# Performance work log

Hardware: AMD Instinct MI355X
Metric: run time of the kernel (lower is better)

The kernel has to match this reference:

```python
"""Hybrid causal decoder trunk: 4 layers with Hymba-style parallel head groups.

Each layer: RMSNorm -> one combined input projection whose columns are split among
three token mixers (dilated sliding-window attention, MoBA block-sparse attention,
NSA native sparse attention) -> concatenation of all head outputs -> one output
projection -> residual add; then RMSNorm -> gated ConvFFN (causal depthwise conv,
width 3) -> residual add. One T5 relative-position bias table is shared by all layers.
A final RMSNorm is applied.

Inputs:  x (BATCH, SEQ, D_MODEL) float32 plus learned parameters (see setup_inputs).
Output:  (BATCH, SEQ, D_MODEL).
"""
import math
import jax, jax.numpy as jnp
from jax import lax

D_MODEL = 2048
BATCH = 2
SEQ = 8192
DEPTH = 4

HEAD_DIM = 64
Q_CHUNK = 128
A_CONFIGS = ((128, 1), (512, 4), (2048, 16))
N_A_GROUPS = len(A_CONFIGS)
A_HEADS_PER_GROUP = 4
A_HEADS = N_A_GROUPS * A_HEADS_PER_GROUP
A_BLOCK = 128
B_HEADS = 8
MOBA_BLOCK = 256
MOBA_TOPK = 3
C_KV_HEADS = 3
C_GROUP = 4
C_HEADS = C_KV_HEADS * C_GROUP
CMP_STRIDE = 16
CMP_LEN = 2 * CMP_STRIDE
CMP_HIDDEN = 128
SLC_BLOCK = 64
SLC_TOPN = 16
WIN = 512
FORCE_SCORE = 1e9
N_HEADS = A_HEADS + B_HEADS + C_HEADS
MIX_WIDTH = N_HEADS * HEAD_DIM
A_WIDTH = 3 * A_HEADS * HEAD_DIM
B_WIDTH = 3 * B_HEADS * HEAD_DIM
C_Q_WIDTH = C_HEADS * HEAD_DIM
C_KV_WIDTH = 6 * C_KV_HEADS * HEAD_DIM
C_GATE_WIDTH = 3 * C_HEADS
IN_WIDTH = A_WIDTH + B_WIDTH + C_Q_WIDTH + C_KV_WIDTH + C_GATE_WIDTH
D_FF = 5632
CONV_WIDTH = 3
N_BUCKETS = 32
T5_MAX_DIST = 2048
EPS = 1e-6
NEG = -1e30
Q_SCALE = HEAD_DIM ** -0.5


def rmsnorm(x, g):
    x32 = x.astype(jnp.float32)
    y = x32 * lax.rsqrt(jnp.mean(x32 * x32, axis=-1, keepdims=True) + EPS)
    return (y * g.astype(jnp.float32)).astype(x.dtype)


def t5_bucket(dist):
    """Causal T5 bucket of distance t - s (negative distances map to bucket 0; masked anyway)."""
    n = jnp.maximum(dist, 0)
    max_exact = N_BUCKETS // 2
    nf = jnp.maximum(n, 1).astype(jnp.float32)
    large = max_exact + (jnp.log(nf / max_exact) / math.log(T5_MAX_DIST / max_exact)
                         * (N_BUCKETS - max_exact)).astype(jnp.int32)
    large = jnp.minimum(large, N_BUCKETS - 1)
    return jnp.where(n < max_exact, n, large)


def masked_softmax(s, mask):
    """Softmax over the last axis in float32; returns probabilities and log-sum-exp."""
    s32 = jnp.where(mask, s.astype(jnp.float32), NEG)
    m = jnp.max(s32, axis=-1, keepdims=True)
    e = jnp.where(mask, jnp.exp(s32 - m), 0.0)
    den = jnp.sum(e, axis=-1, keepdims=True)
    p = e / jnp.maximum(den, 1e-30)
    lse = m[..., 0] + jnp.log(jnp.maximum(den[..., 0], 1e-30))
    return p, lse


def dilated_group(q, k, v, window, dilation, tbl):
    """q,k,v: (B,S,H,dh); query t attends t, t-d, ..., t-window. Keys gathered by stride
    (residue classes mod d), then banded blocks inside each class."""
    B, S, H, dh = q.shape
    L = S // dilation
    nq = -(-L // A_BLOCK)
    Lp = nq * A_BLOCK
    nback = window // dilation

    def to_class(t):
        t = t.reshape(B, L, dilation, H, dh).transpose(0, 2, 3, 1, 4)
        return jnp.pad(t, ((0, 0), (0, 0), (0, 0), (0, Lp - L), (0, 0)))

    def band(t):
        tp = jnp.pad(t, ((0, 0), (0, 0), (0, 0), (A_BLOCK, 0), (0, 0)))
        prev = tp[:, :, :, :Lp].reshape(B, dilation, H, nq, A_BLOCK, dh)
        cur = t.reshape(B, dilation, H, nq, A_BLOCK, dh)
        return jnp.concatenate([prev, cur], axis=4)

    qb = to_class(q).reshape(B, dilation, H, nq, A_BLOCK, dh)
    kb = band(to_class(k))
    vb = band(to_class(v))
    a = jnp.arange(A_BLOCK)[:, None]
    bk = jnp.arange(2 * A_BLOCK)[None, :]
    rel = a + A_BLOCK - bk
    key_idx = jnp.arange(nq)[:, None, None] * A_BLOCK - A_BLOCK + bk[None]
    mask = (rel >= 0)[None] & (rel <= nback)[None] & (key_idx >= 0)
    bias = tbl[:, t5_bucket(rel * dilation)]
    s = jnp.einsum('bdhnqe,bdhnke->bdhnqk', qb, kb) + bias[:, None]
    p, lse = masked_softmax(s, mask)
    o = jnp.einsum('bdhnqk,bdhnke->bdhnqe', p.astype(v.dtype), vb)
    o = o.reshape(B, dilation, H, Lp, dh)[:, :, :, :L].transpose(0, 3, 1, 2, 4).reshape(B, S, H, dh)
    lse = lse.reshape(B, dilation, H, Lp)[:, :, :, :L].transpose(0, 3, 1, 2).reshape(B, S, H)
    return o, lse


def dilated_mixer(pA, tbl_a):
    """pA: (B,S,groups,3,Hg,dh). Group outputs are weighted by their share of the softmax
    denominators (per head slot) and concatenated."""
    B, S = pA.shape[:2]
    outs, lses = [], []
    for g, (w, d) in enumerate(A_CONFIGS):
        o, lse = dilated_group(pA[:, :, g, 0] * Q_SCALE, pA[:, :, g, 1], pA[:, :, g, 2], w, d,
                               tbl_a[g * A_HEADS_PER_GROUP:(g + 1) * A_HEADS_PER_GROUP])
        outs.append(o)
        lses.append(lse)
    alpha = jax.nn.softmax(jnp.stack(lses, axis=2), axis=2)
    o = jnp.stack(outs, axis=2) * alpha[..., None].astype(outs[0].dtype)
    return o.reshape(B, S, A_HEADS * HEAD_DIM)


def moba_mixer(q, k, v, tbl):
    """q,k,v: (B,S,H,dh). Each query: top-3 fully-past blocks by q.mean(k_block) + own block."""
    B, S, H, dh = q.shape
    q, k, v = (t.transpose(0, 2, 1, 3) for t in (q, k, v))
    nb = -(-S // MOBA_BLOCK)
    Sp = nb * MOBA_BLOCK
    kp = jnp.pad(k, ((0, 0), (0, 0), (0, Sp - S), (0, 0)))
    vp = jnp.pad(v, ((0, 0), (0, 0), (0, Sp - S), (0, 0)))
    kb = kp.reshape(B, H, nb, MOBA_BLOCK, dh)
    vb = vp.reshape(B, H, nb, MOBA_BLOCK, dh)
    kmean = jnp.mean(kb.astype(jnp.float32), axis=3).astype(k.dtype)
    topk = min(MOBA_TOPK, nb)
    ar_b = jnp.arange(B)[:, None, None, None]
    ar_h = jnp.arange(H)[None, :, None, None]
    blk_off = jnp.arange(MOBA_BLOCK)

    def chunk(c):
        start = c * Q_CHUNK
        t = start + jnp.arange(Q_CHUNK)
        ob = start // MOBA_BLOCK
        qc = lax.dynamic_slice_in_dim(q, start, Q_CHUNK, axis=2)
        gate = jnp.einsum('bhqe,bhne->bhqn', qc, kmean).astype(jnp.float32)
        past = jnp.arange(nb) < ob
        gate = jnp.where(past, gate, NEG)
        _, idx = lax.top_k(gate, topk)
        sel_ok = idx < ob
        ks = kb[ar_b, ar_h, idx].reshape(B, H, Q_CHUNK, topk * MOBA_BLOCK, dh)
        vs = vb[ar_b, ar_h, idx].reshape(B, H, Q_CHUNK, topk * MOBA_BLOCK, dh)
        pos_s = (idx[..., None] * MOBA_BLOCK + blk_off).reshape(B, H, Q_CHUNK, topk * MOBA_BLOCK)
        mask_s = jnp.repeat(sel_ok, MOBA_BLOCK, axis=-1)
        ko = lax.dynamic_slice_in_dim(kp, ob * MOBA_BLOCK, MOBA_BLOCK, axis=2)
        vo = lax.dynamic_slice_in_dim(vp, ob * MOBA_BLOCK, MOBA_BLOCK, axis=2)
        pos_o = ob * MOBA_BLOCK + blk_off
        mask_o = jnp.broadcast_to(pos_o[None, :] <= t[:, None], (B, H, Q_CHUNK, MOBA_BLOCK))
        s_s = (jnp.einsum('bhqe,bhqke->bhqk', qc, ks)
               + tbl[ar_h, t5_bucket(t[None, None, :, None] - pos_s)])
        s_o = (jnp.einsum('bhqe,bhke->bhqk', qc, ko)
               + tbl[:, t5_bucket(t[:, None] - pos_o[None, :])][None])
        p, _ = masked_softmax(jnp.concatenate([s_s, s_o], -1), jnp.concatenate([mask_s, mask_o], -1))
        p = p.astype(v.dtype)
        n_sel = topk * MOBA_BLOCK
        return (jnp.einsum('bhqk,bhqke->bhqe', p[..., :n_sel], vs)
                + jnp.einsum('bhqk,bhke->bhqe', p[..., n_sel:], vo))

    outs = lax.map(chunk, jnp.arange(S // Q_CHUNK))
    return outs.transpose(1, 0, 3, 2, 4).reshape(B, S, H * dh)


def nsa_mixer(q, kvC, gates, cmp_w1, cmp_w2, cmp_pe, tbl):
    """q: (B,S,HC,dh); kvC: (B,S,6,KV,dh) = k/v of cmp, slc, win branches; gates: (B,S,HC,3)."""
    B, S, _, dh = q.shape
    KV, G = C_KV_HEADS, C_GROUP
    q = q.reshape(B, S, KV, G, dh).transpose(0, 2, 3, 1, 4)
    k_cmp, v_cmp, k_slc, v_slc, k_win, v_win = (kvC[:, :, i].transpose(0, 2, 1, 3) for i in range(6))
    gates = gates.reshape(B, S, KV, G, 3).transpose(0, 2, 3, 1, 4)
    n_cmp = S // CMP_STRIDE - 1
    n_slc = S // SLC_BLOCK
    n_sel = min(SLC_TOPN, n_slc)

    def compress(t, w1, w2, pe):
        sub = t.reshape(B, KV, S // CMP_STRIDE, CMP_STRIDE, dh)
        blocks = jnp.concatenate([sub[:, :, :-1], sub[:, :, 1:]], axis=3) + pe
        return jax.nn.gelu(blocks.reshape(B, KV, n_cmp, CMP_LEN * dh) @ w1) @ w2

    kc = compress(k_cmp, cmp_w1[0], cmp_w2[0], cmp_pe[0])
    vc = compress(v_cmp, cmp_w1[1], cmp_w2[1], cmp_pe[1])
    cmp_end = jnp.arange(n_cmp) * CMP_STRIDE + CMP_LEN - 1
    ci = jnp.arange(n_cmp)[:, None] * CMP_STRIDE
    sj = jnp.arange(n_slc)[None, :] * SLC_BLOCK
    overlap = ((ci < sj + SLC_BLOCK) & (ci + CMP_LEN > sj)).astype(jnp.float32)
    ksb = k_slc.reshape(B, KV, n_slc, SLC_BLOCK, dh)
    vsb = v_slc.reshape(B, KV, n_slc, SLC_BLOCK, dh)
    kwp = jnp.pad(k_win, ((0, 0), (0, 0), (WIN, 0), (0, 0)))
    vwp = jnp.pad(v_win, ((0, 0), (0, 0), (WIN, 0), (0, 0)))
    tbl_kgn = tbl.reshape(KV, G, N_BUCKETS)
    tbl_kng = tbl_kgn.transpose(0, 2, 1)
    ar_b = jnp.arange(B)[:, None, None, None]
    ar_kv = jnp.arange(KV)[None, :, None, None]
    slc_off = jnp.arange(SLC_BLOCK)
    jj = jnp.arange(n_slc)[None, :]

    def chunk(c):
        start = c * Q_CHUNK
        t = start + jnp.arange(Q_CHUNK)
        qc = lax.dynamic_slice_in_dim(q, start, Q_CHUNK, axis=3)
        s_c = jnp.einsum('bkgqe,bkne->bkgqn', qc, kc)
        p_c, _ = masked_softmax(s_c, cmp_end[None, :] <= t[:, None])
        o_c = jnp.einsum('bkgqn,bkne->bkgqe', p_c.astype(v_cmp.dtype), vc)
        imp = jnp.einsum('bkgqn,nj->bkqj', p_c, overlap)
        own = (t // SLC_BLOCK)[:, None]
        valid = jj <= own
        forced = (jj == 0) | (jj == own) | (jj == own - 1)
        score = jnp.where(valid, jnp.where(forced, FORCE_SCORE, imp), -1.0)
        _, idx = lax.top_k(score, n_sel)
        ks = ksb[ar_b, ar_kv, idx].reshape(B, KV, Q_CHUNK, n_sel * SLC_BLOCK, dh)
        vs = vsb[ar_b, ar_kv, idx].reshape(B, KV, Q_CHUNK, n_sel * SLC_BLOCK, dh)
        pos = (idx[..., None] * SLC_BLOCK + slc_off).reshape(B, KV, Q_CHUNK, n_sel * SLC_BLOCK)
        dist = t[None, None, :, None] - pos
        bias_s = tbl_kng[ar_kv, t5_bucket(dist)].transpose(0, 1, 4, 2, 3)
        s_s = jnp.einsum('bkgqe,bkqse->bkgqs', qc, ks) + bias_s
        p_s, _ = masked_softmax(s_s, (dist >= 0)[:, :, None])
        o_s = jnp.einsum('bkgqs,bkqse->bkgqe', p_s.astype(v_slc.dtype), vs)
        kw = lax.dynamic_slice_in_dim(kwp, start, Q_CHUNK + WIN, axis=2)
        vw = lax.dynamic_slice_in_dim(vwp, start, Q_CHUNK + WIN, axis=2)
        pos_w = start - WIN + jnp.arange(Q_CHUNK + WIN)
        dist_w = t[:, None] - pos_w[None, :]
        mask_w = (dist_w >= 0) & (dist_w < WIN) & (pos_w[None, :] >= 0)
        s_w = jnp.einsum('bkgqe,bkse->bkgqs', qc, kw) + tbl_kgn[:, :, t5_bucket(dist_w)]
        p_w, _ = masked_softmax(s_w, mask_w)
        o_w = jnp.einsum('bkgqs,bkse->bkgqe', p_w.astype(v_win.dtype), vw)
        g = lax.dynamic_slice_in_dim(gates, start, Q_CHUNK, axis=3).astype(o_c.dtype)
        return g[..., 0:1] * o_c + g[..., 1:2] * o_s + g[..., 2:3] * o_w

    outs = lax.map(chunk, jnp.arange(S // Q_CHUNK))
    return outs.transpose(1, 0, 4, 2, 3, 5).reshape(B, S, C_HEADS * dh)


def conv_ffn(h, w_up, conv_w, conv_b, w_down):
    S = h.shape[1]
    u = h @ w_up
    up = jnp.pad(u, ((0, 0), (CONV_WIDTH - 1, 0), (0, 0)))
    acc = conv_b
    for j in range(CONV_WIDTH):
        acc = acc + conv_w[j] * up[:, CONV_WIDTH - 1 - j:CONV_WIDTH - 1 - j + S]
    a, g = jnp.split(acc, 2, axis=-1)
    return (jax.nn.silu(g) * a) @ w_down


def setup_inputs(seed: int = 0) -> dict:
    key = jax.random.key(seed)
    ks = jax.random.split(key, 14)
    nrm = jax.random.normal
    f32 = jnp.float32
    return {
        "x": nrm(ks[0], (BATCH, SEQ, D_MODEL), f32),
        "rel_table": 0.5 * nrm(ks[1], (N_HEADS, N_BUCKETS), f32),
        "w_in": nrm(ks[2], (DEPTH, D_MODEL, IN_WIDTH), f32) * D_MODEL ** -0.5,
        "w_out": nrm(ks[3], (DEPTH, MIX_WIDTH, D_MODEL), f32) * MIX_WIDTH ** -0.5,
        "cmp_w1": nrm(ks[4], (DEPTH, 2, CMP_LEN * HEAD_DIM, CMP_HIDDEN), f32) * (CMP_LEN * HEAD_DIM) ** -0.5,
        "cmp_w2": nrm(ks[5], (DEPTH, 2, CMP_HIDDEN, HEAD_DIM), f32) * CMP_HIDDEN ** -0.5,
        "cmp_pe": 0.5 * nrm(ks[6], (DEPTH, 2, CMP_LEN, HEAD_DIM), f32),
        "norm_attn": 1.0 + 0.05 * nrm(ks[7], (DEPTH, D_MODEL), f32),
        "norm_mlp": 1.0 + 0.05 * nrm(ks[8], (DEPTH, D_MODEL), f32),
        "w_up": nrm(ks[9], (DEPTH, D_MODEL, 2 * D_FF), f32) * D_MODEL ** -0.5,
        "conv_w": nrm(ks[10], (DEPTH, CONV_WIDTH, 2 * D_FF), f32) * CONV_WIDTH ** -0.5,
        "conv_b": 0.02 * nrm(ks[11], (DEPTH, 2 * D_FF), f32),
        "w_down": nrm(ks[12], (DEPTH, D_FF, D_MODEL), f32) * D_FF ** -0.5,
        "norm_final": 1.0 + 0.05 * nrm(ks[13], (D_MODEL,), f32),
    }


def reference(x, rel_table, w_in, w_out, cmp_w1, cmp_w2, cmp_pe, norm_attn, norm_mlp,
              w_up, conv_w, conv_b, w_down, norm_final):
    B, S, _ = x.shape
    tbl_a = rel_table[:A_HEADS]
    tbl_b = rel_table[A_HEADS:A_HEADS + B_HEADS]
    tbl_c = rel_table[A_HEADS + B_HEADS:]
    for l in range(DEPTH):
        h = rmsnorm(x, norm_attn[l])
        proj = h @ w_in[l]
        pA = proj[..., :A_WIDTH].reshape(B, S, N_A_GROUPS, 3, A_HEADS_PER_GROUP, HEAD_DIM)
        pB = proj[..., A_WIDTH:A_WIDTH + B_WIDTH].reshape(B, S, 3, B_HEADS, HEAD_DIM)
        pC = proj[..., A_WIDTH + B_WIDTH:]
        o_a = dilated_mixer(pA, tbl_a)
        o_b = moba_mixer(pB[:, :, 0] * Q_SCALE, pB[:, :, 1], pB[:, :, 2], tbl_b)
        q_c = pC[..., :C_Q_WIDTH].reshape(B, S, C_HEADS, HEAD_DIM) * Q_SCALE
        kv_c = pC[..., C_Q_WIDTH:C_Q_WIDTH + C_KV_WIDTH].reshape(B, S, 6, C_KV_HEADS, HEAD_DIM)
        g_c = jax.nn.sigmoid(pC[..., C_Q_WIDTH + C_KV_WIDTH:].reshape(B, S, C_HEADS, 3))
        o_c = nsa_mixer(q_c, kv_c, g_c, cmp_w1[l], cmp_w2[l], cmp_pe[l], tbl_c)
        x = x + jnp.concatenate([o_a, o_b, o_c], axis=-1) @ w_out[l]
        h = rmsnorm(x, norm_mlp[l])
        x = x + conv_ffn(h, w_up[l], conv_w[l], conv_b[l], w_down[l])
    return rmsnorm(x, norm_final)
```

## Files before the change

kernel.hip:

```cpp
#include <hip/hip_runtime.h>
#include <hip/hip_cooperative_groups.h>
#include <cstdio>
#include <cstdint>
namespace cg = cooperative_groups;
namespace pg8 {
#define PG8_LAS __attribute__((address_space(3)))
typedef unsigned short bf16_t;
typedef short bf16x8 __attribute__((ext_vector_type(8)));
typedef float f32x4 __attribute__((ext_vector_type(4)));
typedef unsigned u32x4 __attribute__((ext_vector_type(4)));
constexpr int BM = 256, BK = 64, HALF = 128, HTB = HALF * BK * 2  , STAGE_BYTES = 8 * HTB, NXCD = 8, WGM = 8;

__host__ __device__ __forceinline__ int lds_byte(int r, int c) { const int st = (r >> 4) * 2 + (c >> 5), rr = r & 15, cc = c & 31, ob = rr * 64 + cc * 2; return st * 1024 + (ob ^ (((ob >> 9) & 1) << 5)); }
__host__ __device__ __forceinline__ void stage_rc(int b, int& R, int& C) { const int st = b / 1024, sb = b % 1024, swz = sb ^ (((sb >> 9) & 1) << 5); R = (st >> 1) * 16 + swz / 64; C = (st & 1) * 32 + (swz % 64) / 2; }
__host__ __device__ __forceinline__ int perm32(int rho) { const int n = rho >> 4, i = rho & 15; return 8 * (i >> 2) + 4 * n + (i & 3); }

struct Unit { int pm, pn; };
struct Gemm { const bf16_t* A; const bf16_t* Bt; int M, N, K; };

struct StaticOrder {
    int nM, nN, nwg, G, c;
    __host__ __device__ void init(int M, int N, int G_, int c_) { nM = M / BM; nN = N / BM; nwg = nM * nN; G = G_; c = c_; }
    __host__ __device__ bool next(int i, Unit& u) const {
        const long L = (long)i * G + c; if (L >= nwg) return false;
        int wgid = (int)L; { const int q = nwg / NXCD, r = nwg % NXCD, xcd = wgid % NXCD, off = wgid / NXCD; wgid = (xcd < r ? xcd * (q + 1) : r * (q + 1) + (xcd - r) * q) + off; }
        const int nig = WGM * nN, gid = wgid / nig, fm = gid * WGM, gsz = (nM - fm) < WGM ? (nM - fm) : WGM;
        u.pm = fm + ((wgid % nig) % gsz); u.pn = (wgid % nig) / gsz; return true;
    }
    __device__ __forceinline__ void a_ready(const Unit&) const {}
    __device__ __forceinline__ void done(const Unit&) const {}
};
typedef float f32x2 __attribute__((ext_vector_type(2)));
typedef __bf16 bf16x2_pk __attribute__((ext_vector_type(2)));
__device__ __forceinline__ unsigned cvt_pk_bf16(float lo, float hi) { f32x2 v = {lo, hi}; bf16x2_pk b = __builtin_convertvector(v, bf16x2_pk); return __builtin_bit_cast(unsigned, b); }
__device__ __forceinline__ float row_rstd(const float* ssp, int row) {
    const f32x4* p = (const f32x4*)(ssp + (size_t)row * 32); float s = 0.f;
#pragma unroll
    for (int i = 0; i < 8; ++i) { const f32x4 v = p[i]; s += (v[0] + v[1]) + (v[2] + v[3]); }
    return 1.0f / sqrtf(s * (1.0f / 2048.0f) + 1e-6f);
}
struct EpiScaleBf16 {
    static constexpr bool PERM = true, AFTER_DRAIN = false;
    bf16_t* O; int ldc; const float* ssp;
    __device__ __forceinline__ void operator()(const f32x4 (&acc)[2][2][4][2], const Unit& u, int wr, int wc, int fr, int fq) const {
        const int row0 = u.pm * BM + wr * 64 + fr; const int col0 = u.pn * BM + wc * 32 + 8 * fq;
#pragma unroll
        for (int ai = 0; ai < 2; ++ai)
#pragma unroll
            for (int m = 0; m < 4; ++m) { const int row = row0 + ai * HALF + m * 16; const float rs = row_rstd(ssp, row); bf16_t* rowp = O + (size_t)row * ldc + col0;
#pragma unroll
                for (int bj = 0; bj < 2; ++bj) { const f32x4 v0 = acc[ai][bj][m][0] * rs, v1 = acc[ai][bj][m][1] * rs; u32x4 w;
                    w.x = cvt_pk_bf16(v0[0], v0[1]); w.y = cvt_pk_bf16(v0[2], v0[3]); w.z = cvt_pk_bf16(v1[0], v1[1]); w.w = cvt_pk_bf16(v1[2], v1[3]);
                    *(u32x4*)(rowp + bj * HALF) = w; }
                asm volatile("" ::: "memory"); }
    }
};
struct EpiResid {
    static constexpr bool PERM = false, AFTER_DRAIN = false;
    const float* base; float* X; bf16_t* XB; float* ssp;
    __device__ __forceinline__ void operator()(const f32x4 (&acc)[2][2][4][2], const Unit& u, int wr, int wc, int fr, int fq) const {
        typedef unsigned u32x2v __attribute__((ext_vector_type(2)));
        const int row0 = u.pm * BM + wr * 64 + fr; const int col0 = u.pn * BM + wc * 32 + 4 * fq;
#pragma unroll
        for (int ai = 0; ai < 2; ++ai)
#pragma unroll
            for (int m = 0; m < 4; ++m) { const int row = row0 + ai * HALF + m * 16; const size_t off = (size_t)row * 2048 + col0; float ss = 0.f;
#pragma unroll
                for (int bj = 0; bj < 2; ++bj)
#pragma unroll
                    for (int n = 0; n < 2; ++n) { const size_t o2 = off + bj * HALF + n * 16; const f32x4 v = *(const f32x4*)(base + o2) + acc[ai][bj][m][n];
                        *(f32x4*)(X + o2) = v; u32x2v w; w.x = cvt_pk_bf16(v[0], v[1]); w.y = cvt_pk_bf16(v[2], v[3]); *(u32x2v*)(XB + o2) = w;
                        ss += (v[0] * v[0] + v[1] * v[1]) + (v[2] * v[2] + v[3] * v[3]); }
                ss += __shfl_xor(ss, 16); ss += __shfl_xor(ss, 32);
                if (fq == 0) ssp[(size_t)row * 32 + u.pn * 4 + wc] = ss;
                asm volatile("" ::: "memory"); }
    }
};
template <class Epi, class Sched, bool ALIGN_EPI = false, bool SP2 = false>
__device__ __forceinline__ void gemm_phase(PG8_LAS unsigned char* lds, const Gemm g, const Sched& S, const Epi& E) {
    int tid_ = threadIdx.x; asm volatile("" : "+v"(tid_)); const int tid = tid_, wid = __builtin_amdgcn_readfirstlane(tid >> 6), lane = tid & 63, wr = wid >> 2, wc = wid & 3, fr = lane & 15, fq = lane >> 4;
    const int K = g.K, nt = K / BK;
    unsigned voffA[2], voffB[2];
#pragma unroll
    for (int i = 0; i < 2; ++i) { int R, C; stage_rc(tid * 16 + i * 8192, R, C); const int Rb = Epi::PERM ? ((R & ~31) + perm32(R & 31)) : R;
        voffA[i] = (unsigned)(R * K + C) * 2u; voffB[i] = (unsigned)(Rb * K + C) * 2u; }
    const size_t kstep = (size_t)(BK * 2);
    const size_t hstep = (size_t)HALF * K * 2;
    const size_t tstep = 2 * hstep;
    const unsigned ldsw = (unsigned)wid * 1024u;
    const int aoff = lds_byte(wr * 64 + fr, fq * 8), boff = lds_byte(wc * 32 + fr, fq * 8);
#define PG8_SA(b, h) (((b) * 2 + (h)) * HTB)
#define PG8_SB(b, h) ((4 + (b) * 2 + (h)) * HTB)
#define PG8_STAGE(bufoff, gbase, voff) do { _Pragma("unroll") for (int _i = 0; _i < 2; ++_i) \
        __builtin_amdgcn_global_load_lds((const unsigned*)((const char*)(gbase) + (voff)[_i]), (PG8_LAS unsigned*)(lds + (bufoff) + ldsw + _i * 8192), 16, 0, 0); } while (0)
#define PG8_LDA(dst, b, h) do { _Pragma("unroll") for (int m = 0; m < 4; ++m) _Pragma("unroll") for (int k = 0; k < 2; ++k) dst[m][k] = *(const PG8_LAS bf16x8*)(lds + PG8_SA(b, h) + aoff + m * 2048 + k * 1024); } while (0)
#define PG8_LDB(dst, b, h) do { _Pragma("unroll") for (int n = 0; n < 2; ++n) _Pragma("unroll") for (int k = 0; k < 2; ++k) dst[n][k] = *(const PG8_LAS bf16x8*)(lds + PG8_SB(b, h) + boff + n * 2048 + k * 1024); } while (0)
#define PG8_MMA(ai, bj, At, Bt) do { __builtin_amdgcn_s_setprio(1); _Pragma("unroll") for (int m = 0; m < 4; ++m) _Pragma("unroll") for (int n = 0; n < 2; ++n) _Pragma("unroll") for (int k = 0; k < 2; ++k) \
        acc[ai][bj][m][n] = __builtin_amdgcn_mfma_f32_16x16x32_bf16(Bt[n][k], At[m][k], acc[ai][bj][m][n], 0, 0, 0); __builtin_amdgcn_s_setprio(0); } while (0)
#define PG8_WAIT_V(n) asm volatile("s_waitcnt vmcnt(" #n ")" ::: "memory")
#define PG8_WAIT_L(n) asm volatile("s_waitcnt lgkmcnt(" #n ")" ::: "memory")
#define PG8_BAR __builtin_amdgcn_s_barrier()
#define PG8_SCHED __builtin_amdgcn_sched_barrier(0)
    Unit cur, nxt; int ui = 0;
    if (!S.next(0, cur)) return;
    f32x4 acc[2][2][4][2];
#pragma unroll
    for (int a = 0; a < 2; ++a)
#pragma unroll
        for (int b = 0; b < 2; ++b)
#pragma unroll
            for (int m = 0; m < 4; ++m)
#pragma unroll
                for (int n = 0; n < 2; ++n) acc[a][b][m][n] = (f32x4){0.f, 0.f, 0.f, 0.f};
    bf16x8 At[4][2], B0[2][2], B1[2][2];
    const char* cA = (const char*)g.A + (size_t)cur.pm * tstep; const char* cB = (const char*)g.Bt + (size_t)cur.pn * tstep;
    S.a_ready(cur);
    if constexpr (SP2) {
        PG8_STAGE(PG8_SB(0, 0), cB, voffB); PG8_STAGE(PG8_SB(0, 1), cB + hstep, voffB); PG8_STAGE(PG8_SA(0, 0), cA, voffA); PG8_STAGE(PG8_SA(0, 1), cA + hstep, voffA);
        if (wr == 1) PG8_BAR;
        PG8_WAIT_V(2); PG8_BAR;
        PG8_STAGE(PG8_SB(1, 0), cB + kstep, voffB); PG8_STAGE(PG8_SA(1, 0), cA + kstep, voffA); PG8_STAGE(PG8_SB(1, 1), cB + hstep + kstep, voffB);
        PG8_WAIT_V(6); PG8_BAR;
    } else {
        PG8_STAGE(PG8_SB(0, 0), cB, voffB); PG8_STAGE(PG8_SA(0, 0), cA, voffA); PG8_STAGE(PG8_SB(0, 1), cB + hstep, voffB); PG8_STAGE(PG8_SA(0, 1), cA + hstep, voffA);
        if (wr == 1) PG8_BAR;
        PG8_WAIT_V(4); PG8_BAR;
        PG8_STAGE(PG8_SB(1, 0), cB + kstep, voffB); PG8_STAGE(PG8_SA(1, 0), cA + kstep, voffA); PG8_STAGE(PG8_SB(1, 1), cB + hstep + kstep, voffB);
        PG8_WAIT_V(6); PG8_BAR;
    }
    for (;;) {
        const bool has_next = S.next(ui + 1, nxt);
        const char* nA = has_next ? (const char*)g.A + (size_t)nxt.pm * tstep : cA; const char* nB = has_next ? (const char*)g.Bt + (size_t)nxt.pn * tstep : cB;
        for (int t = 0; t < nt; t += 2) {
            const bool last = (t == nt - 2);
            const char* a1 = cA + (size_t)(t + 1) * kstep;
            const char* a2 = last ? nA : cA + (size_t)(t + 2) * kstep; const char* b2 = last ? nB : cB + (size_t)(t + 2) * kstep;
            const char* a3 = a2 + kstep; const char* b3 = b2 + kstep;
            if (last && has_next) S.a_ready(nxt);
            if constexpr (SP2) {
            PG8_LDB(B0, 0, 0); PG8_LDB(B1, 0, 1); PG8_SCHED; PG8_LDA(At, 0, 0); PG8_STAGE(PG8_SA(1, 1), a1 + hstep, voffA);
            PG8_WAIT_V(8); PG8_WAIT_L(0); PG8_BAR; PG8_MMA(0, 0, At, B0); PG8_MMA(0, 1, At, B1); PG8_BAR; PG8_SCHED;
            PG8_LDA(At, 0, 1); PG8_STAGE(PG8_SB(0, 0), b2, voffB); PG8_STAGE(PG8_SB(0, 1), b2 + hstep, voffB); PG8_STAGE(PG8_SA(0, 0), a2, voffA);
            PG8_WAIT_V(8); PG8_WAIT_L(0); PG8_BAR; PG8_MMA(1, 0, At, B0); PG8_MMA(1, 1, At, B1); PG8_BAR; PG8_SCHED;
            PG8_LDB(B0, 1, 0); PG8_LDB(B1, 1, 1); PG8_SCHED; PG8_LDA(At, 1, 0); PG8_STAGE(PG8_SA(0, 1), a2 + hstep, voffA);
            PG8_WAIT_V(8); PG8_WAIT_L(0); PG8_BAR; PG8_MMA(0, 0, At, B0); PG8_MMA(0, 1, At, B1); PG8_BAR; PG8_SCHED;
            PG8_LDA(At, 1, 1); PG8_STAGE(PG8_SB(1, 0), b3, voffB); PG8_STAGE(PG8_SB(1, 1), b3 + hstep, voffB); PG8_STAGE(PG8_SA(1, 0), a3, voffA);
            PG8_WAIT_V(8); PG8_WAIT_L(0); PG8_BAR; PG8_MMA(1, 0, At, B0); PG8_MMA(1, 1, At, B1); PG8_BAR; PG8_SCHED;
            } else {
            PG8_LDB(B0, 0, 0); PG8_SCHED; PG8_LDA(At, 0, 0); PG8_STAGE(PG8_SA(1, 1), a1 + hstep, voffA);
            PG8_WAIT_L(8); PG8_BAR; PG8_WAIT_L(0); PG8_MMA(0, 0, At, B0); PG8_BAR; PG8_SCHED;
            PG8_LDB(B1, 0, 1); PG8_STAGE(PG8_SB(0, 0), b2, voffB);
            PG8_BAR; PG8_WAIT_L(0); PG8_MMA(0, 1, At, B1); PG8_BAR;
            PG8_LDA(At, 0, 1); PG8_STAGE(PG8_SA(0, 0), a2, voffA);
            PG8_BAR; PG8_WAIT_L(0); PG8_MMA(1, 0, At, B0); PG8_BAR; PG8_SCHED;
            PG8_STAGE(PG8_SB(0, 1), b2 + hstep, voffB);
            PG8_WAIT_V(6); PG8_BAR; PG8_MMA(1, 1, At, B1); PG8_BAR;
            PG8_LDB(B0, 1, 0); PG8_SCHED; PG8_LDA(At, 1, 0); PG8_STAGE(PG8_SA(0, 1), a2 + hstep, voffA);
            PG8_WAIT_L(8); PG8_BAR; PG8_WAIT_L(0); PG8_MMA(0, 0, At, B0); PG8_BAR; PG8_SCHED;
            PG8_LDB(B1, 1, 1); PG8_STAGE(PG8_SB(1, 0), b3, voffB);
            PG8_BAR; PG8_WAIT_L(0); PG8_MMA(0, 1, At, B1); PG8_BAR;
            PG8_LDA(At, 1, 1); PG8_STAGE(PG8_SA(1, 0), a3, voffA);
            PG8_BAR; PG8_WAIT_L(0); PG8_MMA(1, 0, At, B0); PG8_BAR; PG8_SCHED;
            PG8_STAGE(PG8_SB(1, 1), b3 + hstep, voffB);
            PG8_WAIT_V(6); PG8_BAR; PG8_MMA(1, 1, At, B1); PG8_BAR;
            }
        }
        if constexpr (ALIGN_EPI) { if (wr == 0) PG8_BAR; }
        if constexpr (!Epi::AFTER_DRAIN) { E(acc, cur, wr, wc, fr, fq); S.done(cur); }
        if (!has_next) break;
#pragma unroll
        for (int a = 0; a < 2; ++a)
#pragma unroll
            for (int b = 0; b < 2; ++b)
#pragma unroll
                for (int m = 0; m < 4; ++m)
#pragma unroll
                    for (int n = 0; n < 2; ++n) acc[a][b][m][n] = (f32x4){0.f, 0.f, 0.f, 0.f};
        cur = nxt; cA = nA; cB = nB; ++ui;
        if constexpr (ALIGN_EPI) { if (wr == 1) PG8_BAR; }
    }
    PG8_WAIT_V(0);
    if constexpr (!ALIGN_EPI) { if (wr == 0) PG8_BAR; }
    PG8_BAR;
    if constexpr (Epi::AFTER_DRAIN) { E.fused(acc, cur, wr, wc, fr, fq, lds, wid, lane); S.done(cur); }
#undef PG8_SA
#undef PG8_SB
#undef PG8_STAGE
#undef PG8_LDA
#undef PG8_LDB
#undef PG8_MMA
#undef PG8_WAIT_V
#undef PG8_WAIT_L
#undef PG8_BAR
#undef PG8_SCHED
}
}

#define GAS __attribute__((address_space(1)))
#define LAS __attribute__((address_space(3)))
typedef unsigned short bf16_t;
typedef short bf16x8 __attribute__((ext_vector_type(8)));
typedef float f32x4 __attribute__((ext_vector_type(4)));
typedef unsigned u32x4 __attribute__((ext_vector_type(4)));
typedef unsigned u32x2 __attribute__((ext_vector_type(2)));
typedef short s16x4 __attribute__((ext_vector_type(4)));

constexpr int BATCH = 2, SEQ = 8192, DM = 2048, DEPTH = 4, MROWS = BATCH * SEQ;
constexpr int INW = 5796, INP = 5888, DFF = 5632, UPW = 2 * DFF;
constexpr int A_OFF = 0, B_OFF = 2304, CQ_OFF = 3840, CKV_OFF = 4608, CG_OFF = 5760;
constexpr int LUTN = 1536;
constexpr float LOG2E = 1.4426950408889634f, LN2 = 0.6931471805599453f;
constexpr int NTHREADS = 512, NWAVES = 8;

constexpr size_t al256(size_t x) { return (x + 255) & ~(size_t)255; }
constexpr size_t WS_CTL = 0, CTL_BYTES = 1u << 20;
constexpr size_t SZ_WIN = (size_t)INP * DM * 2, SZ_WOUT = (size_t)DM * DM * 2, SZ_WUP = (size_t)UPW * DM * 2, SZ_WDN = (size_t)DM * DFF * 2;
constexpr size_t WS_WIN = CTL_BYTES;
constexpr size_t WS_WOUT = WS_WIN + DEPTH * SZ_WIN;
constexpr size_t WS_WUP = WS_WOUT + DEPTH * SZ_WOUT;
constexpr size_t WS_WDN = WS_WUP + DEPTH * SZ_WUP;
constexpr size_t WS_W1T = WS_WDN + DEPTH * SZ_WDN;
constexpr size_t WS_W2T = WS_W1T + (size_t)DEPTH * 2 * 128 * 2048 * 2;
constexpr size_t WS_CPE = WS_W2T + (size_t)DEPTH * 2 * 64 * 128 * 2;
constexpr size_t WS_GLUT = al256(WS_CPE + (size_t)DEPTH * 2 * 128 * 4);
constexpr size_t WS_X = al256(WS_GLUT + (size_t)32 * LUTN * 4);
constexpr size_t WS_XB = WS_X + (size_t)MROWS * DM * 4;
constexpr size_t WS_SSP = WS_XB + (size_t)MROWS * DM * 2;
constexpr size_t WS_R1 = WS_SSP + (size_t)MROWS * 32 * 4;
constexpr size_t WS_PROJ = WS_R1;
constexpr size_t WS_O = WS_R1 + (size_t)MROWS * INP * 2;
constexpr size_t WS_U = WS_R1;
constexpr size_t SZ_R1 = (size_t)MROWS * UPW * 2;
static_assert((size_t)MROWS * INP * 2 + (size_t)MROWS * DM * 2 <= SZ_R1, "overlay");
constexpr size_t WS_ACT = WS_R1 + SZ_R1;
constexpr size_t WS_TOT = WS_ACT + (size_t)MROWS * DFF * 2;
constexpr size_t WS_LSE = WS_TOT + (size_t)MROWS * 768 * 4;
constexpr size_t WS_KC = WS_LSE + (size_t)MROWS * 12 * 4;
constexpr size_t WS_VC = WS_KC + (size_t)BATCH * 3 * 512 * 64 * 2;
constexpr size_t WS_KMEAN = WS_VC + (size_t)BATCH * 3 * 512 * 64 * 2;
constexpr size_t WS_END = WS_KMEAN + (size_t)BATCH * 8 * 32 * 64 * 4;

constexpr int KP = 160;
constexpr int TILE_B = 64 * KP;
constexpr int L_K0 = 0, L_V0 = TILE_B, L_K1 = 2 * TILE_B, L_V1 = 3 * TILE_B;
constexpr int L_LUT = 4 * TILE_B;
constexpr int L_IMP = L_LUT + 4 * LUTN * 4;
constexpr int L_SEL = L_IMP + 65536;
constexpr int L_TL = L_SEL + 2048;
constexpr int L_MISC = L_TL + 2048;
constexpr int L_WUN = L_MISC + 64;
constexpr int LDS_BYTES = 147456;
static_assert(L_MISC + 256 <= LDS_BYTES, "lds map");

struct Params {
    const float* x; const float* rel; const float* w_in; const float* w_out; const float* cmp_w1; const float* cmp_w2; const float* cmp_pe;
    const float* norm_attn; const float* norm_mlp; const float* w_up; const float* conv_w; const float* conv_b; const float* w_down; const float* norm_final;
    float* out; unsigned char* ws;
};

typedef float f32x2_t __attribute__((ext_vector_type(2))); typedef __bf16 bf16x2_t __attribute__((ext_vector_type(2)));
__device__ __forceinline__ unsigned cvtpk(float lo, float hi) { f32x2_t v = {lo, hi}; bf16x2_t b = __builtin_convertvector(v, bf16x2_t); return __builtin_bit_cast(unsigned, b); }
__device__ __forceinline__ float bf2f(unsigned short b) { return __uint_as_float(((unsigned)b) << 16); }
__device__ __forceinline__ float bflo(unsigned w) { return __uint_as_float(w << 16); }
__device__ __forceinline__ float bfhi(unsigned w) { return __uint_as_float(w & 0xffff0000u); }
__device__ __forceinline__ float fexp2(float x) { return __builtin_amdgcn_exp2f(x); }
__device__ __forceinline__ void lds_wait() { asm volatile("s_waitcnt lgkmcnt(0)" ::: "memory"); }
__device__ __forceinline__ s16x4 tr_read(const LAS unsigned char* p) { return __builtin_bit_cast(s16x4, __builtin_amdgcn_ds_read_tr16_b64_v4i16((LAS s16x4*)p)); }
__device__ __forceinline__ f32x4 mfma16(bf16x8 a, bf16x8 b, f32x4 c) { return __builtin_amdgcn_mfma_f32_16x16x32_bf16(a, b, c, 0, 0, 0); }

__device__ __forceinline__ int t5_bucket(int n) {
    if (n < 16) return n < 0 ? 0 : n;
    int b = 16;
    b += n >= 22; b += n >= 30; b += n >= 40; b += n >= 54; b += n >= 73; b += n >= 99; b += n >= 134; b += n >= 182;
    b += n >= 246; b += n >= 332; b += n >= 450; b += n >= 609; b += n >= 825; b += n >= 1117; b += n >= 1513;
    return b;
}
__device__ __forceinline__ bool is_qcol(int n) { return (n < 2304) ? ((n % 768) < 256) : ((n < 2816) || (n >= 3840 && n < 4608)); }

template <int MODE>
__device__ __forceinline__ void p0_item(const float* W, int K, int Nsrc, bf16_t* WT, const float* kscale, LAS float* scr, int kb, int nb, int lane) {
    const int k0 = 64 * kb, n0 = 32 * nb;
    const int nd = n0 + (lane & 31);
    int sc = nd; float cs = 1.f; bool ok = true;
    if (MODE == 0) { ok = nd < INW; if (is_qcol(nd)) cs = 0.125f; }
    if (MODE == 2) { const int pn = nd >> 8, r = nd & 255; sc = (r >= 128 ? DFF : 0) + 128 * pn + (r & 127); }
#pragma unroll 8
    for (int i = 0; i < 32; ++i) { const int kk = 2 * i + (lane >> 5); float v = 0.f;
        if (ok) { v = W[(size_t)(k0 + kk) * Nsrc + sc] * cs; if (MODE != 1) v *= kscale[k0 + kk]; }
        scr[kk * 33 + (lane & 31)] = v; }
    lds_wait();
    const int c = lane & 7;
#pragma unroll
    for (int j = 0; j < 4; ++j) { const int n = (lane >> 3) + 8 * j; const LAS float* s = scr + (8 * c) * 33 + n;
        u32x4 o; o.x = cvtpk(s[0 * 33], s[1 * 33]); o.y = cvtpk(s[2 * 33], s[3 * 33]); o.z = cvtpk(s[4 * 33], s[5 * 33]); o.w = cvtpk(s[6 * 33], s[7 * 33]);
        *(u32x4*)(WT + (size_t)(n0 + n) * K + k0 + 8 * c) = o; }
    lds_wait();
}

__device__ __forceinline__ void p0_prologue(const Params& P, LAS unsigned char* lds, int tid, int lane, int wave) {
    unsigned char* ws = P.ws;
    LAS float* scr = (LAS float*)(lds + wave * 16384);
    const int G = gridDim.x, gw = blockIdx.x * NWAVES + wave, NGW = G * NWAVES;
    constexpr int I_IN = 32 * (INP / 32), I_OUT = 32 * 64, I_UP = 32 * (UPW / 32), I_DN = (DFF / 64) * 64, I_W1 = 2 * 32 * 4, I_W2 = 2 * 2 * 2;
    constexpr int I_LAYER = I_IN + I_OUT + I_UP + I_DN + I_W1 + I_W2;
    for (int it = gw; it < DEPTH * I_LAYER; it += NGW) {
        const int l = it / I_LAYER; int r = it % I_LAYER;
        if (r < I_IN) { p0_item<0>(P.w_in + (size_t)l * DM * INW, DM, INW, (bf16_t*)(ws + WS_WIN + l * SZ_WIN), P.norm_attn + l * DM, scr, r / (INP / 32), r % (INP / 32), lane); continue; } r -= I_IN;
        if (r < I_OUT) { p0_item<1>(P.w_out + (size_t)l * DM * DM, DM, DM, (bf16_t*)(ws + WS_WOUT + l * SZ_WOUT), nullptr, scr, r / 64, r % 64, lane); continue; } r -= I_OUT;
        if (r < I_UP) { p0_item<2>(P.w_up + (size_t)l * DM * UPW, DM, UPW, (bf16_t*)(ws + WS_WUP + l * SZ_WUP), P.norm_mlp + l * DM, scr, r / (UPW / 32), r % (UPW / 32), lane); continue; } r -= I_UP;
        if (r < I_DN) { p0_item<1>(P.w_down + (size_t)l * DFF * DM, DFF, DM, (bf16_t*)(ws + WS_WDN + l * SZ_WDN), nullptr, scr, r / 64, r % 64, lane); continue; } r -= I_DN;
        if (r < I_W1) { const int i = r / 128, rr = r % 128; p0_item<1>(P.cmp_w1 + (size_t)(l * 2 + i) * 2048 * 128, 2048, 128, (bf16_t*)(ws + WS_W1T) + (size_t)(l * 2 + i) * 128 * 2048, nullptr, scr, rr / 4, rr % 4, lane); continue; } r -= I_W1;
        { const int i = r / 4, rr = r % 4; p0_item<1>(P.cmp_w2 + (size_t)(l * 2 + i) * 128 * 64, 128, 64, (bf16_t*)(ws + WS_W2T) + (size_t)(l * 2 + i) * 64 * 128, nullptr, scr, rr / 2, rr % 2, lane); }
    }
    for (int m = gw; m < MROWS; m += NGW) {
        const f32x4* xr = (const f32x4*)(P.x + (size_t)m * DM) + lane; float s = 0.f;
        u32x2* ob = (u32x2*)((bf16_t*)(ws + WS_XB) + (size_t)m * DM) + lane;
#pragma unroll
        for (int j = 0; j < 8; ++j) { const f32x4 v = xr[64 * j]; s += (v[0] * v[0] + v[1] * v[1]) + (v[2] * v[2] + v[3] * v[3]); u32x2 w; w.x = cvtpk(v[0], v[1]); w.y = cvtpk(v[2], v[3]); ob[64 * j] = w; }
#pragma unroll
        for (int o = 1; o < 64; o <<= 1) s += __shfl_xor(s, o);
        if (lane < 32) ((float*)(ws + WS_SSP))[(size_t)m * 32 + lane] = (lane == 0) ? s : 0.f;
    }
    for (int i = blockIdx.x * NTHREADS + tid; i < 32 * LUTN; i += G * NTHREADS) { const int h = i / LUTN, n = i % LUTN; ((float*)(ws + WS_GLUT))[i] = P.rel[h * 32 + t5_bucket(n)] * LOG2E; }
    if (blockIdx.x < DEPTH * 2) {
        __syncthreads();
        const int li = blockIdx.x, kp = tid >> 7, hid = tid & 127; const float* pe = P.cmp_pe + (size_t)li * 2048; const float* w1 = P.cmp_w1 + (size_t)li * 2048 * 128;
        float s = 0.f;
#pragma unroll 8
        for (int k = kp * 512; k < kp * 512 + 512; ++k) s += pe[k] * w1[(size_t)k * 128 + hid];
        LAS float* red = (LAS float*)lds; red[tid] = s; __syncthreads();
        if (tid < 128) ((float*)(ws + WS_CPE))[li * 128 + tid] = (red[tid] + red[tid + 128]) + (red[tid + 256] + red[tid + 384]);
        __syncthreads();
    }
}

struct Src { const bf16_t* kb; const bf16_t* vb; int stride; int dil; int roff; };

template <int QG, int MODE>
__device__ __forceinline__ void flash_run(LAS unsigned char* lds, const Src S, const int ntiles, const bf16x8 (&qf)[QG][2], f32x4 (&o)[QG][4], float (&m)[QG], float (&l)[QG],
                                          const int qc, const int qcw_min, const int qcw_max, const int maxrel, const LAS unsigned* selp, const LAS unsigned* wunp,
                                          const float (&invl)[QG], LAS float* impw, const bool imp_acc, const int lutslot, const int lane, const int tid) {
    const LAS int* tl = (const LAS int*)(lds + L_TL);
    const LAS float* lut = (const LAS float*)(lds + L_LUT) + lutslot * LUTN;
    const int srow = tid >> 3, sch = tid & 7;
    const int g = lane >> 4, i16 = lane & 15;
    u32x4 kreg = {0, 0, 0, 0}, vreg = {0, 0, 0, 0};
    float carryB = 0.f;
#define FL_ISSUE(i) do { int c_ = tl[2 * (i)] + srow; c_ = c_ < 0 ? 0 : c_; const size_t off_ = (size_t)(c_ * S.dil + S.roff) * S.stride + sch * 8; \
        kreg = *(const u32x4*)(S.kb + off_); if (!(MODE & 2)) vreg = *(const u32x4*)(S.vb + off_); } while (0)
#define FL_COMMIT(b) do { *(LAS u32x4*)(lds + ((b) ? L_K1 : L_K0) + srow * KP + sch * 16) = kreg; if (!(MODE & 2)) *(LAS u32x4*)(lds + ((b) ? L_V1 : L_V0) + srow * KP + sch * 16) = vreg; } while (0)
    __syncthreads();
    if (ntiles > 0) { FL_ISSUE(0); FL_COMMIT(0); }
    __syncthreads();
    for (int i = 0; i < ntiles; ++i) {
        if (i + 1 < ntiles) FL_ISSUE(i + 1);
        const int k0 = tl[2 * i], tag = tl[2 * i + 1];
        bool skip = (k0 > qcw_max) || (maxrel != 0x7fffffff && k0 + 63 < qcw_min - maxrel);
        if (tag >= 0) { const unsigned w = wunp[tag >> 5]; if (!((w >> (tag & 31)) & 1u)) skip = true; }
        if (MODE & 4) skip = false;
        if (!skip) {
            const LAS unsigned char* Ks = lds + ((i & 1) ? L_K1 : L_K0);
            const LAS unsigned char* Vs = lds + ((i & 1) ? L_V1 : L_V0);
            bool allowed = true;
            if (tag >= 0) { const unsigned w = selp[tag >> 5]; allowed = ((w >> (tag & 31)) & 1u) != 0u; }
            bf16x8 kf[4][2];
#pragma unroll
            for (int kt = 0; kt < 4; ++kt)
#pragma unroll
                for (int ks = 0; ks < 2; ++ks) kf[kt][ks] = *(const LAS bf16x8*)(Ks + (16 * kt + i16) * KP + ks * 64 + g * 16);
            float impA[4] = {0.f, 0.f, 0.f, 0.f}, impB[4] = {0.f, 0.f, 0.f, 0.f};
#pragma unroll
            for (int qg = 0; qg < QG; ++qg) {
                f32x4 s[4];
#pragma unroll
                for (int kt = 0; kt < 4; ++kt) { s[kt] = (f32x4){0.f, 0.f, 0.f, 0.f};
#pragma unroll
                    for (int ks = 0; ks < 2; ++ks) s[kt] = mfma16(kf[kt][ks], qf[qg][ks], s[kt]); }
                float mx = -1e30f;
#pragma unroll
                for (int kt = 0; kt < 4; ++kt)
#pragma unroll
                    for (int r = 0; r < 4; ++r) { const int kc = k0 + 16 * kt + 4 * g + r; const int rel = qc - kc;
                        const bool ok = allowed && ((unsigned)rel <= (unsigned)maxrel) && (kc >= 0);
                        float sc = s[kt][r] * LOG2E;
                        if (MODE & 1) { unsigned di = (unsigned)(rel * S.dil); di = di < (unsigned)(LUTN - 1) ? di : (unsigned)(LUTN - 1); sc += lut[qg * LUTN + di]; }
                        sc = ok ? sc : -1e30f; s[kt][r] = sc; mx = fmaxf(mx, sc); }
                mx = fmaxf(mx, __shfl_xor(mx, 16)); mx = fmaxf(mx, __shfl_xor(mx, 32));
                const float mnew = fmaxf(m[qg], mx); const float alpha = fexp2(m[qg] - mnew); m[qg] = mnew;
                float rs = 0.f;
#pragma unroll
                for (int kt = 0; kt < 4; ++kt)
#pragma unroll
                    for (int r = 0; r < 4; ++r) { const float p = (s[kt][r] > -5e29f) ? fexp2(s[kt][r] - mnew) : 0.f; s[kt][r] = p; rs += p; }
                rs += __shfl_xor(rs, 16); rs += __shfl_xor(rs, 32);
                l[qg] = l[qg] * alpha + rs;
                if (MODE & 4) {
#pragma unroll
                    for (int kt = 0; kt < 4; ++kt) { impA[kt] += ((s[kt][0] + s[kt][1]) + (s[kt][2] + s[kt][3])) * invl[qg]; impB[kt] += s[kt][3] * invl[qg]; }
                }
                if (!(MODE & 2)) {
#pragma unroll
                    for (int dt = 0; dt < 4; ++dt) o[qg][dt] = o[qg][dt] * alpha;
                    bf16x8 pf[2];
#pragma unroll
                    for (int s2 = 0; s2 < 2; ++s2) { u32x4 w; w.x = cvtpk(s[2 * s2][0], s[2 * s2][1]); w.y = cvtpk(s[2 * s2][2], s[2 * s2][3]); w.z = cvtpk(s[2 * s2 + 1][0], s[2 * s2 + 1][1]); w.w = cvtpk(s[2 * s2 + 1][2], s[2 * s2 + 1][3]);
                        pf[s2] = __builtin_bit_cast(bf16x8, w); }
#pragma unroll
                    for (int dt = 0; dt < 4; ++dt)
#pragma unroll
                        for (int s2 = 0; s2 < 2; ++s2) { const LAS unsigned char* vp = Vs + (32 * s2 + 4 * g + (i16 >> 2)) * KP + (16 * dt + 4 * (i16 & 3)) * 2;
                            const s16x4 lo = tr_read(vp), hi = tr_read(vp + 16 * KP);
                            const bf16x8 vf = {lo[0], lo[1], lo[2], lo[3], hi[0], hi[1], hi[2], hi[3]};
                            o[qg][dt] = mfma16(vf, pf[s2], o[qg][dt]); }
                }
                if (QG > 1) asm volatile("" ::: "memory");
            }
            if (MODE & 4) {
                const int srcl = (lane + 48) & 63;
#pragma unroll
                for (int kt = 0; kt < 4; ++kt) { const float pb = (kt == 0) ? carryB : impB[kt == 0 ? 0 : kt - 1];
                    const float x0 = __shfl(pb, srcl), x1 = __shfl(impB[kt], srcl); const float add = (g == 0) ? x0 : x1;
                    const int J = 4 * ((k0 >> 4) + kt) + g; const float prevv = imp_acc ? impw[i16 * 128 + J] : 0.f; impw[i16 * 128 + J] = prevv + impA[kt] + add; }
                carryB = impB[3];
            }
        }
        if (i + 1 < ntiles) FL_COMMIT((i + 1) & 1);
        __syncthreads();
    }
#undef FL_ISSUE
#undef FL_COMMIT
}

template <int QG> __device__ __forceinline__ void flash_init(f32x4 (&o)[QG][4], float (&m)[QG], float (&l)[QG]) {
#pragma unroll
    for (int q = 0; q < QG; ++q) { m[q] = -1e30f; l[q] = 0.f;
#pragma unroll
        for (int d = 0; d < 4; ++d) o[q][d] = (f32x4){0.f, 0.f, 0.f, 0.f}; }
}
__device__ __forceinline__ void load_lut(LAS unsigned char* lds, const float* glut, int head, int slot, int tid) {
    LAS float* lut = (LAS float*)(lds + L_LUT) + slot * LUTN; const float* src = glut + (size_t)head * LUTN;
    for (int i = tid; i < LUTN; i += NTHREADS) lut[i] = src[i];
}
__device__ __forceinline__ int next_unit(unsigned* ctr, LAS unsigned char* lds, int tid) {
    LAS int* slot = (LAS int*)(lds + L_MISC);
    __syncthreads();
    if (tid == 0) *slot = (int)atomicAdd(ctr, 1u);
    __syncthreads();
    return *slot;
}

__device__ __forceinline__ void unit_mixA(const Params& P, LAS unsigned char* lds, int uid, int tid, int lane, int wave) {
    unsigned char* ws = P.ws; const bf16_t* proj = (const bf16_t*)(ws + WS_PROJ);
    const int b = uid / 768; int rem = uid % 768; const int gi = rem / 256; rem %= 256; const int hs = rem / 64, idx = rem % 64;
    const int d = gi == 0 ? 1 : (gi == 1 ? 4 : 16); const int rc = idx % d, nb = idx / d;
    const int g = lane >> 4, i16 = lane & 15;
    load_lut(lds, (const float*)(ws + WS_GLUT), gi * 4 + hs, 0, tid);
    const int ntiles = nb == 0 ? 2 : 4;
    if (tid < 4) { LAS int* tl = (LAS int*)(lds + L_TL); const int i = tid + (nb == 0 ? 2 : 0); if (i < 4) { tl[2 * tid] = nb * 128 - 128 + 64 * i; tl[2 * tid + 1] = -1; } }
    const int qi = nb * 128 + 16 * wave + i16; const int tok = qi * d + rc; const size_t row = (size_t)b * SEQ + tok;
    const int colq = A_OFF + gi * 768 + hs * 64;
    bf16x8 qf[1][2];
#pragma unroll
    for (int ks = 0; ks < 2; ++ks) qf[0][ks] = *(const bf16x8*)(proj + row * INP + colq + ks * 32 + g * 8);
    f32x4 o[1][4]; float m[1], l[1]; flash_init<1>(o, m, l);
    const float il[1] = {0.f};
    Src S{proj + (size_t)b * SEQ * INP + colq + 256, proj + (size_t)b * SEQ * INP + colq + 512, INP, d, rc};
    flash_run<1, 1>(lds, S, ntiles, qf, o, m, l, qi, nb * 128 + 16 * wave, nb * 128 + 16 * wave + 15, 128, nullptr, nullptr, il, nullptr, false, 0, lane, tid);
    const float inv = l[0] > 0.f ? 1.f / l[0] : 0.f;
    bf16_t* O = (bf16_t*)(ws + WS_O) + row * 2048 + gi * 256 + hs * 64;
#pragma unroll
    for (int dt = 0; dt < 4; ++dt) { u32x2 w; w.x = cvtpk(o[0][dt][0] * inv, o[0][dt][1] * inv); w.y = cvtpk(o[0][dt][2] * inv, o[0][dt][3] * inv); *(u32x2*)(O + 16 * dt + 4 * g) = w; }
    if (g == 0) ((float*)(ws + WS_LSE))[row * 12 + gi * 4 + hs] = (m[0] + __log2f(fmaxf(l[0], 1e-30f))) * LN2;
}

__device__ __forceinline__ void unit_moba(const Params& P, LAS unsigned char* lds, int b, int h, int c, int tid, int lane, int wave) {
    unsigned char* ws = P.ws; const bf16_t* proj = (const bf16_t*)(ws + WS_PROJ);
    const int g = lane >> 4, i16 = lane & 15;
    const int t0 = c * 128, ob = t0 >> 8;
    load_lut(lds, (const float*)(ws + WS_GLUT), 12 + h, 0, tid);
    LAS float* km = (LAS float*)(lds + L_IMP);
    { const float* src = (const float*)(ws + WS_KMEAN) + (size_t)(b * 8 + h) * 2048; for (int i = tid; i < 2048; i += NTHREADS) km[i] = src[i]; }
    LAS unsigned* misc = (LAS unsigned*)(lds + L_MISC);
    if (tid == 0) misc[1] = 0u;
    __syncthreads();
    const int tok = t0 + 16 * wave + i16; const size_t row = (size_t)b * SEQ + tok;
    const int colq = B_OFF + h * 64;
    bf16x8 qf[1][2];
#pragma unroll
    for (int ks = 0; ks < 2; ++ks) qf[0][ks] = *(const bf16x8*)(proj + row * INP + colq + ks * 32 + g * 8);
    unsigned sel = 0u;
    if (ob > 0) {
        float gt[8];
#pragma unroll
        for (int k = 0; k < 8; ++k) gt[k] = 0.f;
#pragma unroll 1
        for (int dc = 0; dc < 8; ++dc) { const u32x4 qw = *(const u32x4*)(proj + row * INP + colq + dc * 8);
            const float q0 = bflo(qw.x), q1 = bfhi(qw.x), q2 = bflo(qw.y), q3 = bfhi(qw.y), q4 = bflo(qw.z), q5 = bfhi(qw.z), q6 = bflo(qw.w), q7 = bfhi(qw.w);
#pragma unroll
            for (int k = 0; k < 8; ++k) { const LAS f32x4* kr = (const LAS f32x4*)(km + (8 * g + k) * 64 + dc * 8); const f32x4 a = kr[0], bq = kr[1];
                gt[k] += (q0 * a[0] + q1 * a[1]) + (q2 * a[2] + q3 * a[3]) + (q4 * bq[0] + q5 * bq[1]) + (q6 * bq[2] + q7 * bq[3]); } }
#pragma unroll
        for (int k = 0; k < 8; ++k) if (8 * g + k >= ob) gt[k] = -INFINITY;
#pragma unroll
        for (int it = 0; it < 3; ++it) {
            float best = -INFINITY; int bi = 99;
#pragma unroll
            for (int k = 0; k < 8; ++k) if (gt[k] > best) { best = gt[k]; bi = 8 * g + k; }
#pragma unroll
            for (int off = 16; off <= 32; off <<= 1) { const float ob_ = __shfl_xor(best, off); const int oi = __shfl_xor(bi, off); if (ob_ > best || (ob_ == best && oi < bi)) { best = ob_; bi = oi; } }
            if (bi < 32) { sel |= 1u << bi;
#pragma unroll
                for (int k = 0; k < 8; ++k) if (8 * g + k == bi) gt[k] = -INFINITY; }
        }
    }
    unsigned wu = sel;
#pragma unroll
    for (int off = 1; off < 16; off <<= 1) wu |= (unsigned)__shfl_xor((int)wu, off);
    wu = (unsigned)__builtin_amdgcn_readfirstlane((int)wu);
    LAS unsigned* selS = (LAS unsigned*)(lds + L_SEL); LAS unsigned* wunS = (LAS unsigned*)(lds + L_WUN) + wave * 4;
    if (g == 0) selS[(16 * wave + i16) * 4] = sel;
    if (lane == 0) wunS[0] = wu;
    __syncthreads();
    unsigned um = 0u;
#pragma unroll
    for (int w8 = 0; w8 < 8; ++w8) um |= ((const LAS unsigned*)(lds + L_WUN))[w8 * 4];
    if (tid == 0) { LAS int* tl = (LAS int*)(lds + L_TL); int n = 0;
        for (int blk = 0; blk < ob; ++blk) if ((um >> blk) & 1u) for (int s4 = 0; s4 < 4; ++s4) { tl[2 * n] = blk * 256 + 64 * s4; tl[2 * n + 1] = blk; ++n; }
        for (int k0 = ob * 256; k0 < t0 + 128; k0 += 64) { tl[2 * n] = k0; tl[2 * n + 1] = -1; ++n; }
        misc[2] = (unsigned)n; }
    __syncthreads();
    const int ntiles = (int)misc[2];
    f32x4 o[1][4]; float m[1], l[1]; flash_init<1>(o, m, l);
    const float il[1] = {0.f};
    Src S{proj + (size_t)b * SEQ * INP + colq + 512, proj + (size_t)b * SEQ * INP + colq + 1024, INP, 1, 0};
    flash_run<1, 1>(lds, S, ntiles, qf, o, m, l, tok, t0 + 16 * wave, t0 + 16 * wave + 15, 0x7fffffff, selS + (16 * wave + i16) * 4, wunS, il, nullptr, false, 0, lane, tid);
    const float inv = l[0] > 0.f ? 1.f / l[0] : 0.f;
    bf16_t* O = (bf16_t*)(ws + WS_O) + row * 2048 + 768 + h * 64;
#pragma unroll
    for (int dt = 0; dt < 4; ++dt) { u32x2 w; w.x = cvtpk(o[0][dt][0] * inv, o[0][dt][1] * inv); w.y = cvtpk(o[0][dt][2] * inv, o[0][dt][3] * inv); *(u32x2*)(O + 16 * dt + 4 * g) = w; }
}

__device__ __forceinline__ float sigmoidf_(float x) { return 1.f / (1.f + __expf(-x)); }
__device__ __forceinline__ void unit_nsa(const Params& P, LAS unsigned char* lds, int b, int kv, int c, int tid, int lane, int wave) {
    unsigned char* ws = P.ws; const bf16_t* proj = (const bf16_t*)(ws + WS_PROJ);
    const int g = lane >> 4, i16 = lane & 15;
    const int t0 = c * 128;
    const int tok = t0 + 16 * wave + i16; const size_t row = (size_t)b * SEQ + tok;
    for (int q = 0; q < 4; ++q) load_lut(lds, (const float*)(ws + WS_GLUT), 20 + kv * 4 + q, q, tid);
    LAS int* tl = (LAS int*)(lds + L_TL);
    LAS unsigned* misc = (LAS unsigned*)(lds + L_MISC);
    LAS unsigned* selS = (LAS unsigned*)(lds + L_SEL);
    LAS float* impw = (LAS float*)(lds + L_IMP) + wave * 2048;
    const int ntc = ((t0 + 96) >> 4) / 64 + 1;
    if (tid < ntc) { tl[2 * tid] = 64 * tid; tl[2 * tid + 1] = -1; }
    if (tid < 4) misc[4 + tid] = 0u;
    LAS unsigned* wunS = (LAS unsigned*)(lds + L_WUN) + wave * 4;
    float* tot = (float*)(ws + WS_TOT) + row * 768 + (kv * 4) * 64;
    const bf16_t* gatep = proj + row * INP + CG_OFF + (kv * 4) * 3;
    const int qcc = (tok - 31) >> 4;
    const int qcw0 = (t0 + 16 * wave - 31) >> 4, qcw1 = (t0 + 16 * wave + 15 - 31) >> 4;
#pragma unroll 1
    for (int hp = 0; hp < 2; ++hp) {
        bf16x8 qf[2][2];
#pragma unroll
        for (int q = 0; q < 2; ++q)
#pragma unroll
            for (int ks = 0; ks < 2; ++ks) qf[q][ks] = *(const bf16x8*)(proj + row * INP + CQ_OFF + (kv * 4 + hp * 2 + q) * 64 + ks * 32 + g * 8);
        f32x4 o[2][4]; float m[2], l[2]; flash_init<2>(o, m, l);
        float il[2] = {0.f, 0.f};
#ifdef NSA_CMP_FAKEKV
        Src S{proj + (size_t)b * SEQ * INP + CKV_OFF + 4 * 192 + kv * 64, proj + (size_t)b * SEQ * INP + CKV_OFF + 5 * 192 + kv * 64, INP, 1, 0};
#else
        Src S{(const bf16_t*)(ws + WS_KC) + (size_t)(b * 3 + kv) * 512 * 64, (const bf16_t*)(ws + WS_VC) + (size_t)(b * 3 + kv) * 512 * 64, 64, 1, 0};
#endif
#ifdef NSA_CMP_SINGLE
        flash_run<2, 0>(lds, S, ntc, qf, o, m, l, qcc, qcw0, qcw1, 0x7fffffff, nullptr, nullptr, il, nullptr, false, 0, lane, tid);
#pragma unroll
        for (int q = 0; q < 2; ++q) il[q] = l[q] > 0.f ? 1.f / l[q] : 0.f;
        (void)impw;
#elif !defined(NSA_NO_CMP)
        flash_run<2, 2>(lds, S, ntc, qf, o, m, l, qcc, qcw0, qcw1, 0x7fffffff, nullptr, nullptr, il, nullptr, false, 0, lane, tid);
#pragma unroll
        for (int q = 0; q < 2; ++q) { il[q] = l[q] > 0.f ? 1.f / l[q] : 0.f; l[q] = 0.f; }
        flash_run<2, 4>(lds, S, ntc, qf, o, m, l, qcc, qcw0, qcw1, 0x7fffffff, nullptr, nullptr, il, impw, hp != 0, 0, lane, tid);
#else
        (void)S; (void)impw;
#endif
#pragma unroll
        for (int q = 0; q < 2; ++q) { const float gt = sigmoidf_(bf2f(gatep[(hp * 2 + q) * 3 + 0])); const float sc = il[q] * gt;
#pragma unroll
            for (int dt = 0; dt < 4; ++dt) *(f32x4*)(tot + (hp * 2 + q) * 64 + 16 * dt + 4 * g) = o[q][dt] * sc; }
    }
#ifndef NSA_NO_TOPK
    lds_wait();
    unsigned wun0 = 0u, wun1 = 0u, wun2 = 0u, wun3 = 0u;
#pragma unroll 1
    for (int q = 0; q < 16; ++q) {
        const int t = t0 + 16 * wave + q, own = t >> 6;
        const int ncand = own - 2 > 0 ? own - 2 : 0; const int nforced = own >= 2 ? 3 : own + 1; const int K = 16 - nforced;
        const int j0 = lane, j1 = lane + 64;
        const bool c0 = (j0 >= 1) && (j0 <= own - 2), c1 = (j1 <= own - 2);
        const unsigned k0 = c0 ? (__float_as_uint(impw[q * 128 + j0]) + 1u) : 0u, k1 = c1 ? (__float_as_uint(impw[q * 128 + j1]) + 1u) : 0u;
        bool s0 = c0, s1 = c1;
        if (ncand > K) {
            unsigned T = 0u;
            for (int bit = 31; bit >= 0; --bit) { const unsigned Tn = T | (1u << bit);
                const int cnt = __popcll(__ballot(k0 >= Tn)) + __popcll(__ballot(k1 >= Tn)); if (cnt >= K) T = Tn; }
            const bool g0 = k0 > T, g1 = k1 > T; const int ng = __popcll(__ballot(g0)) + __popcll(__ballot(g1)); const int need = K - ng;
            const unsigned long long e0 = __ballot(k0 == T), e1 = __ballot(k1 == T); const unsigned long long lt = (1ull << lane) - 1ull;
            const int r0 = __popcll(e0 & lt), r1 = __popcll(e0) + __popcll(e1 & lt);
            s0 = g0 || (k0 == T && r0 < need); s1 = g1 || (k1 == T && r1 < need);
        }
        s0 = s0 || (j0 == 0) || (j0 == own) || (j0 == own - 1); s1 = s1 || (j1 == own) || (j1 == own - 1);
        const unsigned long long m0 = __ballot(s0), m1 = __ballot(s1);
        const unsigned w0 = (unsigned)m0, w1 = (unsigned)(m0 >> 32), w2 = (unsigned)m1, w3 = (unsigned)(m1 >> 32);
        if (lane == 0) { selS[(16 * wave + q) * 4 + 0] = w0; selS[(16 * wave + q) * 4 + 1] = w1; selS[(16 * wave + q) * 4 + 2] = w2; selS[(16 * wave + q) * 4 + 3] = w3; }
        wun0 |= w0; wun1 |= w1; wun2 |= w2; wun3 |= w3;
    }
    if (lane == 0) { wunS[0] = wun0; wunS[1] = wun1; wunS[2] = wun2; wunS[3] = wun3; }
    __syncthreads();
    if (tid < 4) { unsigned u_ = 0u; for (int w8 = 0; w8 < 8; ++w8) u_ |= ((const LAS unsigned*)(lds + L_WUN))[w8 * 4 + tid]; misc[4 + tid] = u_; }
    __syncthreads();
    const LAS unsigned* selp = selS + (16 * wave + i16) * 4;
    const int ownmax = (t0 + 127) >> 6;
    if (tid == 0) { int n = 0; for (int j = 0; j <= ownmax; ++j) if ((misc[4 + (j >> 5)] >> (j & 31)) & 1u) { tl[2 * n] = 64 * j; tl[2 * n + 1] = j; ++n; } misc[2] = (unsigned)n; }
    __syncthreads();
    const int nts = (int)misc[2];
#else
    const int ownmax = (t0 + 127) >> 6; const int nts = 0; const LAS unsigned* selp = nullptr; (void)selS; (void)wunS;
#endif
    const int kfirst = t0 - 512 > 0 ? t0 - 512 : 0; const int ntw = (t0 + 128 - kfirst) / 64;
#pragma unroll 1
    for (int hp = 0; hp < 2; ++hp) {
        bf16x8 qf[2][2];
#pragma unroll
        for (int q = 0; q < 2; ++q)
#pragma unroll
            for (int ks = 0; ks < 2; ++ks) qf[q][ks] = *(const bf16x8*)(proj + row * INP + CQ_OFF + (kv * 4 + hp * 2 + q) * 64 + ks * 32 + g * 8);
        f32x4 o[2][4]; float m[2], l[2];
        const float il[2] = {0.f, 0.f};
        __syncthreads();
        if (tid == 0) { int n = 0; for (int j = 0; j <= ownmax; ++j) if ((misc[4 + (j >> 5)] >> (j & 31)) & 1u) { tl[2 * n] = 64 * j; tl[2 * n + 1] = j; ++n; } }
#ifndef NSA_NO_SLC
        { flash_init<2>(o, m, l);
          Src S{proj + (size_t)b * SEQ * INP + CKV_OFF + 2 * 192 + kv * 64, proj + (size_t)b * SEQ * INP + CKV_OFF + 3 * 192 + kv * 64, INP, 1, 0};
          flash_run<2, 1>(lds, S, nts, qf, o, m, l, tok, t0 + 16 * wave, t0 + 16 * wave + 15, 0x7fffffff, selp, wunS, il, nullptr, false, hp * 2, lane, tid);
#pragma unroll
          for (int q = 0; q < 2; ++q) { const float gt = sigmoidf_(bf2f(gatep[(hp * 2 + q) * 3 + 1])); const float sc = (l[q] > 0.f ? 1.f / l[q] : 0.f) * gt;
#pragma unroll
              for (int dt = 0; dt < 4; ++dt) { float* tp = tot + (hp * 2 + q) * 64 + 16 * dt + 4 * g; *(f32x4*)tp = *(const f32x4*)tp + o[q][dt] * sc; } }
        }
#endif
        if (tid < ntw) { tl[2 * tid] = kfirst + 64 * tid; tl[2 * tid + 1] = -1; }
        { flash_init<2>(o, m, l);
          Src S{proj + (size_t)b * SEQ * INP + CKV_OFF + 4 * 192 + kv * 64, proj + (size_t)b * SEQ * INP + CKV_OFF + 5 * 192 + kv * 64, INP, 1, 0};
#ifndef NSA_NO_WIN
          flash_run<2, 1>(lds, S, ntw, qf, o, m, l, tok, t0 + 16 * wave, t0 + 16 * wave + 15, 511, nullptr, nullptr, il, nullptr, false, hp * 2, lane, tid);
#else
          (void)S;
#endif
          bf16_t* O = (bf16_t*)(ws + WS_O) + row * 2048 + 1280 + (kv * 4) * 64;
#pragma unroll
          for (int q = 0; q < 2; ++q) { const float gt = sigmoidf_(bf2f(gatep[(hp * 2 + q) * 3 + 2])); const float sc = (l[q] > 0.f ? 1.f / l[q] : 0.f) * gt;
#pragma unroll
              for (int dt = 0; dt < 4; ++dt) { const f32x4 v = *(const f32x4*)(tot + (hp * 2 + q) * 64 + 16 * dt + 4 * g) + o[q][dt] * sc;
                  u32x2 w; w.x = cvtpk(v[0], v[1]); w.y = cvtpk(v[2], v[3]); *(u32x2*)(O + (hp * 2 + q) * 64 + 16 * dt + 4 * g) = w; } }
        }
    }
}

__device__ __forceinline__ float gelu_tanh(float x) { const float u = 0.7978845608028654f * (x + 0.044715f * x * x * x); const float e = __expf(2.f * u); const float th = 1.f - 2.f / (1.f + e); return 0.5f * x * (1.f + th); }
__device__ __forceinline__ void item_compress(const Params& P, int layer, int it, int lane) {
    unsigned char* ws = P.ws; const bf16_t* proj = (const bf16_t*)(ws + WS_PROJ);
    const int nt = it & 31; int r = it >> 5; const int which = r & 1; r >>= 1; const int kv = r % 3, b = r / 3;
    const int g = lane >> 4, i16 = lane & 15;
    int n = 16 * nt + i16; const int nld = n > 510 ? 510 : n;
    const bf16_t* w1t = (const bf16_t*)(ws + WS_W1T) + (size_t)(layer * 2 + which) * 128 * 2048;
    const bf16_t* w2t = (const bf16_t*)(ws + WS_W2T) + (size_t)(layer * 2 + which) * 64 * 128;
    const float* cpe = (const float*)(ws + WS_CPE) + (layer * 2 + which) * 128;
    const bf16_t* src = proj + ((size_t)b * SEQ + 16 * nld) * INP + CKV_OFF + which * 192 + kv * 64 + 8 * g;
    f32x4 acc[8];
#pragma unroll
    for (int h = 0; h < 8; ++h) acc[h] = (f32x4){0.f, 0.f, 0.f, 0.f};
    for (int ks = 0; ks < 64; ++ks) {
        const bf16x8 bfrag = *(const bf16x8*)(src + (size_t)(ks >> 1) * INP + (ks & 1) * 32);
#pragma unroll
        for (int h = 0; h < 8; ++h) { const bf16x8 af = *(const bf16x8*)(w1t + (size_t)(16 * h + i16) * 2048 + 32 * ks + 8 * g); acc[h] = mfma16(af, bfrag, acc[h]); }
    }
    bf16x8 pf[4];
#pragma unroll
    for (int s = 0; s < 4; ++s) { float hv[8];
#pragma unroll
        for (int r2 = 0; r2 < 4; ++r2) { hv[r2] = gelu_tanh(acc[2 * s][r2] + cpe[32 * s + 4 * g + r2]); hv[4 + r2] = gelu_tanh(acc[2 * s + 1][r2] + cpe[32 * s + 16 + 4 * g + r2]); }
        u32x4 w; w.x = cvtpk(hv[0], hv[1]); w.y = cvtpk(hv[2], hv[3]); w.z = cvtpk(hv[4], hv[5]); w.w = cvtpk(hv[6], hv[7]); pf[s] = __builtin_bit_cast(bf16x8, w); }
    bf16_t* dst = (bf16_t*)(ws + (which ? WS_VC : WS_KC)) + ((size_t)(b * 3 + kv) * 512 + n) * 64;
#pragma unroll
    for (int et = 0; et < 4; ++et) { f32x4 oc = {0.f, 0.f, 0.f, 0.f};
#pragma unroll
        for (int s = 0; s < 4; ++s) { const bf16_t* wp = w2t + (size_t)(16 * et + i16) * 128 + 32 * s + 4 * g; const u32x2 lo = *(const u32x2*)wp, hi = *(const u32x2*)(wp + 16);
            u32x4 w; w.x = lo.x; w.y = lo.y; w.z = hi.x; w.w = hi.y; oc = mfma16(__builtin_bit_cast(bf16x8, w), pf[s], oc); }
#ifdef PROBE_CLAMP
#pragma unroll
        for (int r2 = 0; r2 < 4; ++r2) oc[r2] = fminf(fmaxf(oc[r2], -100.f), 100.f);
#endif
        u32x2 w; w.x = cvtpk(oc[0], oc[1]); w.y = cvtpk(oc[2], oc[3]); *(u32x2*)(dst + 16 * et + 4 * g) = w; }
}
__device__ __forceinline__ void item_kmean(const Params& P, int it, int lane) {
    unsigned char* ws = P.ws; const bf16_t* proj = (const bf16_t*)(ws + WS_PROJ);
    const int blk = it & 31, h = (it >> 5) & 7, b = it >> 8;
    const bf16_t* src = proj + ((size_t)b * SEQ + blk * 256) * INP + B_OFF + 512 + h * 64 + lane;
    float s = 0.f;
#pragma unroll 8
    for (int r = 0; r < 256; ++r) s += bf2f(src[(size_t)r * INP]);
    ((float*)(ws + WS_KMEAN))[(size_t)it * 64 + lane] = s * (1.f / 256.f);
}
__device__ __forceinline__ void item_combineA(const Params& P, int row, int lane) {
    unsigned char* ws = P.ws; const float* lse = (const float*)(ws + WS_LSE) + (size_t)row * 12; bf16_t* O = (bf16_t*)(ws + WS_O) + (size_t)row * 2048;
#pragma unroll
    for (int k = 0; k < 3; ++k) { const int chunk = lane + 64 * k; const int col = 4 * chunk; const int gi = col >> 8, hs = (col >> 6) & 3;
        const float a0 = lse[hs], a1 = lse[4 + hs], a2 = lse[8 + hs]; const float mx = fmaxf(a0, fmaxf(a1, a2));
        const float e0 = __expf(a0 - mx), e1 = __expf(a1 - mx), e2 = __expf(a2 - mx); const float al = (gi == 0 ? e0 : (gi == 1 ? e1 : e2)) / (e0 + e1 + e2);
        const u32x2 w = *(const u32x2*)(O + col); u32x2 r; r.x = cvtpk(bflo(w.x) * al, bfhi(w.x) * al); r.y = cvtpk(bflo(w.y) * al, bfhi(w.y) * al); *(u32x2*)(O + col) = r; }
}

__device__ __forceinline__ void phase_conv(const Params& P, int layer, int tid) {
    unsigned char* ws = P.ws; const bf16_t* U = (const bf16_t*)(ws + WS_U); bf16_t* ACT = (bf16_t*)(ws + WS_ACT);
    const float* cw = P.conv_w + (size_t)layer * 3 * UPW; const float* cb = P.conv_b + (size_t)layer * UPW;
    constexpr int NCH = DFF / 8, TB = 16, NTB = MROWS / TB;
    for (int it = blockIdx.x * NTHREADS + tid; it < NCH * NTB; it += gridDim.x * NTHREADS) {
        const int ch = it % NCH, tb = it / NCH; const int c = ch * 8; const int ua = 256 * (c >> 7) + (c & 127);
        float wa[3][8], wg[3][8], ba[8], bg[8];
#pragma unroll
        for (int j = 0; j < 3; ++j)
#pragma unroll
            for (int e = 0; e < 8; ++e) { wa[j][e] = cw[(size_t)j * UPW + c + e]; wg[j][e] = cw[(size_t)j * UPW + DFF + c + e]; }
#pragma unroll
        for (int e = 0; e < 8; ++e) { ba[e] = cb[c + e]; bg[e] = cb[DFF + c + e]; }
        const int row0 = tb * TB; const bool first = (row0 % SEQ) == 0;
        float a1[8], a2[8], g1[8], g2[8];
        {
            u32x4 pa1 = {0, 0, 0, 0}, pa2 = {0, 0, 0, 0}, pg1 = {0, 0, 0, 0}, pg2 = {0, 0, 0, 0};
            if (!first) { pa1 = *(const u32x4*)(U + (size_t)(row0 - 1) * UPW + ua); pa2 = *(const u32x4*)(U + (size_t)(row0 - 2) * UPW + ua);
                          pg1 = *(const u32x4*)(U + (size_t)(row0 - 1) * UPW + ua + 128); pg2 = *(const u32x4*)(U + (size_t)(row0 - 2) * UPW + ua + 128); }
#pragma unroll
            for (int e = 0; e < 4; ++e) { a1[2 * e] = bflo(pa1[e]); a1[2 * e + 1] = bfhi(pa1[e]); a2[2 * e] = bflo(pa2[e]); a2[2 * e + 1] = bfhi(pa2[e]);
                                          g1[2 * e] = bflo(pg1[e]); g1[2 * e + 1] = bfhi(pg1[e]); g2[2 * e] = bflo(pg2[e]); g2[2 * e + 1] = bfhi(pg2[e]); }
        }
#pragma unroll 4
        for (int t = 0; t < TB; ++t) {
            const u32x4 pa = *(const u32x4*)(U + (size_t)(row0 + t) * UPW + ua), pg = *(const u32x4*)(U + (size_t)(row0 + t) * UPW + ua + 128);
            float a0[8], g0[8], r[8];
#pragma unroll
            for (int e = 0; e < 4; ++e) { a0[2 * e] = bflo(pa[e]); a0[2 * e + 1] = bfhi(pa[e]); g0[2 * e] = bflo(pg[e]); g0[2 * e + 1] = bfhi(pg[e]); }
#pragma unroll
            for (int e = 0; e < 8; ++e) { const float ya = ba[e] + wa[0][e] * a0[e] + wa[1][e] * a1[e] + wa[2][e] * a2[e]; const float yg = bg[e] + wg[0][e] * g0[e] + wg[1][e] * g1[e] + wg[2][e] * g2[e];
                r[e] = ya * yg / (1.f + __expf(-yg)); a2[e] = a1[e]; a1[e] = a0[e]; g2[e] = g1[e]; g1[e] = g0[e]; }
            u32x4 w; w.x = cvtpk(r[0], r[1]); w.y = cvtpk(r[2], r[3]); w.z = cvtpk(r[4], r[5]); w.w = cvtpk(r[6], r[7]);
            *(u32x4*)(ACT + (size_t)(row0 + t) * DFF + c) = w;
        }
    }
}

#define XB_TMO      128
#define XB_XCNT(j)  (256  + 64 * (j))
#define XB_XSUB(j)  (1280 + 64 * (j))
#define XB_XGEN(j)  (2304 + 64 * (j))
#define XB_TOP      3328
#define XB_TOPGEN   3392
#define XCD_BAR_WORDS 3456
#define XB_SPIN_CAP (1u << 27)

__device__ __forceinline__ unsigned xb_ld(unsigned* p)              { return __hip_atomic_load(p, __ATOMIC_RELAXED, __HIP_MEMORY_SCOPE_AGENT); }
__device__ __forceinline__ unsigned xb_add(unsigned* p, unsigned v) { return __hip_atomic_fetch_add(p, v, __ATOMIC_RELAXED, __HIP_MEMORY_SCOPE_AGENT); }
__device__ __forceinline__ unsigned xb_xcc_id() { return (unsigned)__builtin_amdgcn_s_getreg((3 << 11) | 20) & 0xFu; }
#define XB_SPIN(cond, bar) do { unsigned _sp = 0; while (cond) { __builtin_amdgcn_s_sleep(1); \
    if ((++_sp & 255u) == 0u) { if (xb_ld(&(bar)[XB_TMO])) break; if (_sp > XB_SPIN_CAP) { atomicAdd(&(bar)[XB_TMO], 1u); break; } } } } while (0)

struct XcdBarrier {
    unsigned* bar; unsigned x;
    volatile LAS unsigned* st;
};

__device__ __forceinline__ XcdBarrier xcd_barrier_post(unsigned* bar, volatile LAS unsigned* st) {
    XcdBarrier b; b.bar = bar; b.x = xb_xcc_id(); b.st = st;
    if (threadIdx.x == 0) (void)xb_add(&bar[XB_XCNT(b.x)], 1u);
    return b;
}
__device__ __forceinline__ void xcd_barrier_complete(unsigned* bar, unsigned x, unsigned& nloc, unsigned& nx) {
    const unsigned G = gridDim.x * gridDim.y * gridDim.z;
    unsigned sum, cnt, mine, sp = 0u;
    for (;;) {
        sum = 0u; cnt = 0u; mine = 0u;
#pragma unroll
        for (unsigned j = 0; j < 16; ++j) { const unsigned c = xb_ld(&bar[XB_XCNT(j)]); sum += c; cnt += (c > 0u) ? 1u : 0u; mine = (j == x) ? c : mine; }
        if (sum == G) break;
        __builtin_amdgcn_s_sleep(1);
        if ((++sp & 255u) == 0u) { if (xb_ld(&bar[XB_TMO])) break; if (sp > XB_SPIN_CAP) { atomicAdd(&bar[XB_TMO], 1u); break; } }
    }
    nloc = mine > 0u ? mine : 1u; nx = cnt > 0u ? cnt : 1u;
}

__device__ __forceinline__ void xcd_barrier(const XcdBarrier& b) {
    asm volatile("s_waitcnt vmcnt(0)" ::: "memory");
    __syncthreads();
    if (threadIdx.x == 0) {
        unsigned* bar = b.bar;
        __builtin_amdgcn_s_waitcnt(0);
        unsigned nloc = b.st[0], nx = b.st[1];
        if (nloc == 0u) { xcd_barrier_complete(bar, b.x, nloc, nx); b.st[0] = nloc; b.st[1] = nx; }
        const unsigned old = xb_add(&bar[XB_XSUB(b.x)], 1u);
        const unsigned gen = old / nloc;
        if (old + 1u == (gen + 1u) * nloc) {
            __builtin_amdgcn_fence(__ATOMIC_RELEASE, "agent");
            asm volatile("s_waitcnt vmcnt(0)" ::: "memory");
            const unsigned og = xb_add(&bar[XB_TOP], 1u);
            const unsigned tg = og / nx;
            if (og + 1u == (tg + 1u) * nx) xb_add(&bar[XB_TOPGEN], 1u);
            else XB_SPIN(xb_ld(&bar[XB_TOPGEN]) == tg, bar);
            __builtin_amdgcn_fence(__ATOMIC_ACQUIRE, "agent");
            xb_add(&bar[XB_XGEN(b.x)], 1u);
            asm volatile("s_waitcnt vmcnt(0)" ::: "memory");
        } else {
            XB_SPIN(xb_ld(&bar[XB_XGEN(b.x)]) == gen, bar);
            __builtin_amdgcn_fence(__ATOMIC_ACQUIRE, "agent");
            asm volatile("s_waitcnt vmcnt(0)" ::: "memory");
        }
    }
    __syncthreads();
}

__global__ void __launch_bounds__(NTHREADS) fwd_megakernel(Params P) {
    extern __shared__ __attribute__((aligned(16))) unsigned char lds_raw[];
    LAS unsigned char* lds = (LAS unsigned char*)lds_raw;
    int tid0 = threadIdx.x;
    unsigned char* ws0 = P.ws;
    volatile LAS unsigned* bst = (volatile LAS unsigned*)(lds + LDS_BYTES - 64);
    if (threadIdx.x < 2) bst[threadIdx.x] = 0u;
    __syncthreads();
    (void)xcd_barrier_post((unsigned*)(P.ws + WS_CTL) + 4096, bst);
#define GRID_BAR() do { XcdBarrier b_; b_.bar = (unsigned*)(ws0 + WS_CTL) + 4096; b_.x = xb_xcc_id(); b_.st = (volatile LAS unsigned*)(lds + LDS_BYTES - 64); xcd_barrier(b_); } while (0)
    { const int tid = tid0, lane = tid & 63, wave = __builtin_amdgcn_readfirstlane(tid >> 6);

#ifndef SKIP_P0
    p0_prologue(P, lds, tid, lane, wave);
#endif
    }
    GRID_BAR();

#pragma unroll 1
    for (int layer = 0; layer < DEPTH; ++layer) {
        asm volatile("" : "+v"(tid0), "+s"(ws0));
        const int tid = tid0, lane = tid & 63, wave = __builtin_amdgcn_readfirstlane(tid >> 6);
        const int G = gridDim.x, gw = blockIdx.x * NWAVES + wave, NGW = G * NWAVES;
        unsigned char* ws = ws0;
        unsigned* ctl = (unsigned*)(ws + WS_CTL);
        const float* xbase = layer == 0 ? P.x : (const float*)(ws + WS_X);
#ifdef PROBE_ZERO_O
        for (size_t i = (size_t)blockIdx.x * NTHREADS + tid; i < (size_t)MROWS * 2048 / 8; i += (size_t)G * NTHREADS) ((u32x4*)(ws + WS_O))[i] = (u32x4){0u, 0u, 0u, 0u};
#endif
        { pg8::Gemm gm{(const pg8::bf16_t*)(ws + WS_XB), (const pg8::bf16_t*)(ws + WS_WIN + layer * SZ_WIN), MROWS, INP, DM};
          pg8::StaticOrder S; S.init(MROWS, INP, G, (int)blockIdx.x);
          pg8::EpiScaleBf16 E{(pg8::bf16_t*)(ws + WS_PROJ), INP, (const float*)(ws + WS_SSP)};
          pg8::gemm_phase<pg8::EpiScaleBf16, pg8::StaticOrder, true, true>(lds, gm, S, E); }
        GRID_BAR();
#ifndef SKIP_CMP
        for (int it = gw; it < 384 + 512; it += NGW) { if (it < 384) item_compress(P, layer, it, lane); else item_kmean(P, it - 384, lane); }
#endif
#ifndef SKIP_MIXA
        for (;;) { const int u = next_unit(ctl + 64 * (layer * 2 + 0), lds, tid); if (u >= 1536) break; unit_mixA(P, lds, u, tid, lane, wave); }
#endif
        GRID_BAR();
        for (int r = gw; r < MROWS; r += NGW) item_combineA(P, r, lane);
        for (;;) { const int u = next_unit(ctl + 64 * (layer * 2 + 1), lds, tid); if (u >= 384 + 1024) break;
            if (u < 384) {
#ifndef SKIP_NSA
                unit_nsa(P, lds, (u % 6) / 3, (u % 6) % 3, 63 - u / 6, tid, lane, wave);
#endif
            } else { const int v = u - 384;
#ifndef SKIP_MOBA
                unit_moba(P, lds, (v % 16) / 8, (v % 16) % 8, 63 - v / 16, tid, lane, wave);
#endif
            } }
        GRID_BAR();
        { pg8::Gemm gm{(const pg8::bf16_t*)(ws + WS_O), (const pg8::bf16_t*)(ws + WS_WOUT + layer * SZ_WOUT), MROWS, DM, DM};
          pg8::StaticOrder S; S.init(MROWS, DM, G, (int)blockIdx.x);
          pg8::EpiResid E{xbase, (float*)(ws + WS_X), (pg8::bf16_t*)(ws + WS_XB), (float*)(ws + WS_SSP)};
          pg8::gemm_phase<pg8::EpiResid, pg8::StaticOrder, true, true>(lds, gm, S, E); }
        GRID_BAR();
        { pg8::Gemm gm{(const pg8::bf16_t*)(ws + WS_XB), (const pg8::bf16_t*)(ws + WS_WUP + layer * SZ_WUP), MROWS, UPW, DM};
          pg8::StaticOrder S; S.init(MROWS, UPW, G, (int)blockIdx.x);
          pg8::EpiScaleBf16 E{(pg8::bf16_t*)(ws + WS_U), UPW, (const float*)(ws + WS_SSP)};
          pg8::gemm_phase<pg8::EpiScaleBf16, pg8::StaticOrder, true, true>(lds, gm, S, E); }
        GRID_BAR();
#ifndef SKIP_CONV
        phase_conv(P, layer, tid);
#endif
        GRID_BAR();
        { pg8::Gemm gm{(const pg8::bf16_t*)(ws + WS_ACT), (const pg8::bf16_t*)(ws + WS_WDN + layer * SZ_WDN), MROWS, DM, DFF};
          pg8::StaticOrder S; S.init(MROWS, DM, G, (int)blockIdx.x);
          pg8::EpiResid E{(const float*)(ws + WS_X), (float*)(ws + WS_X), (pg8::bf16_t*)(ws + WS_XB), (float*)(ws + WS_SSP)};
          pg8::gemm_phase<pg8::EpiResid, pg8::StaticOrder, true, true>(lds, gm, S, E); }
        GRID_BAR();
    }
    const int tid = tid0, lane = tid & 63, wave = __builtin_amdgcn_readfirstlane(tid >> 6);
    const int G = gridDim.x, gw = blockIdx.x * NWAVES + wave, NGW = G * NWAVES;
    unsigned char* ws = ws0; (void)tid; (void)G;
    for (int mrow = gw; mrow < MROWS; mrow += NGW) {
        const f32x4* xr = (const f32x4*)((const float*)(ws + WS_X) + (size_t)mrow * DM) + lane; const f32x4* gr = (const f32x4*)P.norm_final + lane;
        f32x4 v[8]; float s = 0.f;
#pragma unroll
        for (int j = 0; j < 8; ++j) { v[j] = xr[64 * j]; s += (v[j][0] * v[j][0] + v[j][1] * v[j][1]) + (v[j][2] * v[j][2] + v[j][3] * v[j][3]); }
#pragma unroll
        for (int o = 1; o < 64; o <<= 1) s += __shfl_xor(s, o);
        const float rs = 1.0f / sqrtf(s * (1.0f / DM) + 1e-6f);
        f32x4* orow = (f32x4*)(P.out + (size_t)mrow * DM) + lane;
#pragma unroll
        for (int j = 0; j < 8; ++j) orow[64 * j] = v[j] * rs * gr[64 * j];
    }
}

extern "C" void kernel_launch(void* const* d_in, const int* in_sizes, int n_in, void* d_out, int out_size, void* d_ws, size_t ws_size, hipStream_t stream) {
    static int grid = 0;
    if (grid == 0) {
        if (n_in != 14 || ws_size < WS_END) { fprintf(stderr, "kernel_launch: unexpected n_in %d or workspace %zu < %zu\n", n_in, ws_size, (size_t)WS_END); grid = -1; return; }
        int dev = 0, cus = 0, per_cu = 0;
        hipGetDevice(&dev); hipDeviceGetAttribute(&cus, hipDeviceAttributeMultiprocessorCount, dev);
        if (hipFuncSetAttribute((const void*)fwd_megakernel, hipFuncAttributeMaxDynamicSharedMemorySize, LDS_BYTES) != hipSuccess) { fprintf(stderr, "kernel_launch: hipFuncSetAttribute failed\n"); grid = -1; return; }
        if (hipOccupancyMaxActiveBlocksPerMultiprocessor(&per_cu, (const void*)fwd_megakernel, NTHREADS, LDS_BYTES) != hipSuccess || per_cu < 1) { fprintf(stderr, "kernel_launch: occupancy query says %d\n", per_cu); per_cu = 1; }
        (void)hipGetLastError();
        grid = cus * 1;
    }
    if (grid < 0) return;
    hipMemsetAsync((char*)d_ws + WS_CTL, 0, CTL_BYTES, stream);
    Params p{};
    p.x = (const float*)d_in[0]; p.rel = (const float*)d_in[1]; p.w_in = (const float*)d_in[2]; p.w_out = (const float*)d_in[3]; p.cmp_w1 = (const float*)d_in[4]; p.cmp_w2 = (const float*)d_in[5];
    p.cmp_pe = (const float*)d_in[6]; p.norm_attn = (const float*)d_in[7]; p.norm_mlp = (const float*)d_in[8]; p.w_up = (const float*)d_in[9]; p.conv_w = (const float*)d_in[10]; p.conv_b = (const float*)d_in[11];
    p.w_down = (const float*)d_in[12]; p.norm_final = (const float*)d_in[13]; p.out = (float*)d_out; p.ws = (unsigned char*)d_ws;
    void* args[] = {&p};
    hipError_t e = hipLaunchCooperativeKernel((const void*)fwd_megakernel, dim3(grid), dim3(NTHREADS), args, LDS_BYTES, stream);
    if (e != hipSuccess) fprintf(stderr, "kernel_launch: cooperative launch failed: %s (grid %d)\n", hipGetErrorString(e), grid);
}
```

Baseline: 13.37 ms.

## Restructure flash tile loop, vectorize epilogue rstd, batch compress loads, rematerialize lane ids

The flash attention loop is split into a per-tile helper and unrolled by two with double register prefetch, so two tiles are loaded ahead. V fragments are hoisted ahead of the softmax, and a uniform-bias fast path skips per-element masking and LUT lookups. The GEMM scale epilogue now computes each row's rstd once per lane and broadcasts it with shuffles instead of recomputing it per fragment. The compress loop batches its weight loads two k-steps at a time, and thread and lane ids are rebuilt from mbcnt to free VGPRs. Debug DUP_* macros are added but are off by default. The risks are higher register pressure and the changed masking path, which no longer guards exp2 against fully masked rows.

```diff
diff --git a/kernel.hip b/kernel.hip
--- a/kernel.hip
+++ b/kernel.hip
@@ -43,16 +43,31 @@
     static constexpr bool PERM = true, AFTER_DRAIN = false;
     bf16_t* O; int ldc; const float* ssp;
     __device__ __forceinline__ void operator()(const f32x4 (&acc)[2][2][4][2], const Unit& u, int wr, int wc, int fr, int fq) const {
-        const int row0 = u.pm * BM + wr * 64 + fr; const int col0 = u.pn * BM + wc * 32 + 8 * fq;
+        const int lane = fq * 16 + fr;
+        const int rbase = u.pm * BM + wr * 64;
+        f32x4 t[2][8];
+#pragma unroll
+        for (int j = 0; j < 2; ++j) { const int q = 2 * lane + j; const int row = rbase + (q >> 6) * HALF + (q & 63);
+            const f32x4* p = (const f32x4*)(ssp + (size_t)row * 32);
+#pragma unroll
+            for (int i = 0; i < 8; ++i) t[j][i] = p[i]; }
+        __builtin_amdgcn_sched_barrier(0);
+        float rsv[2];
+#pragma unroll
+        for (int j = 0; j < 2; ++j) { float sm = 0.f;
+#pragma unroll
+            for (int i = 0; i < 8; ++i) sm += (t[j][i][0] + t[j][i][1]) + (t[j][i][2] + t[j][i][3]);
+            rsv[j] = 1.0f / sqrtf(sm * (1.0f / 2048.0f) + 1e-6f); }
+        const int row0 = rbase + fr; const int col0 = u.pn * BM + wc * 32 + 8 * fq;
 #pragma unroll
         for (int ai = 0; ai < 2; ++ai)
 #pragma unroll
-            for (int m = 0; m < 4; ++m) { const int row = row0 + ai * HALF + m * 16; const float rs = row_rstd(ssp, row); bf16_t* rowp = O + (size_t)row * ldc + col0;
-#pragma unroll
-                for (int bj = 0; bj < 2; ++bj) { const f32x4 v0 = acc[ai][bj][m][0] * rs, v1 = acc[ai][bj][m][1] * rs; u32x4 w;
-                    w.x = cvt_pk_bf16(v0[0], v0[1]); w.y = cvt_pk_bf16(v0[2], v0[3]); w.z = cvt_pk_bf16(v1[0], v1[1]); w.w = cvt_pk_bf16(v1[2], v1[3]);
-                    *(u32x4*)(rowp + bj * HALF) = w; }
-                asm volatile("" ::: "memory"); }
+            for (int m = 0; m < 4; ++m) { const int q = ai * 64 + m * 16 + fr; const float v0 = __shfl(rsv[0], q >> 1), v1 = __shfl(rsv[1], q >> 1); const float rs = (q & 1) ? v1 : v0;
+                bf16_t* rowp = O + (size_t)(row0 + ai * HALF + m * 16) * ldc + col0;
+#pragma unroll
+                for (int bj = 0; bj < 2; ++bj) { const f32x4 v0_ = acc[ai][bj][m][0] * rs, v1_ = acc[ai][bj][m][1] * rs; u32x4 w;
+                    w.x = cvt_pk_bf16(v0_[0], v0_[1]); w.y = cvt_pk_bf16(v0_[2], v0_[3]); w.z = cvt_pk_bf16(v1_[0], v1_[1]); w.w = cvt_pk_bf16(v1_[2], v1_[3]);
+                    *(u32x4*)(rowp + bj * HALF) = w; } }
     }
 };
 struct EpiResid {
@@ -77,8 +92,8 @@
     }
 };
 template <class Epi, class Sched, bool ALIGN_EPI = false, bool SP2 = false>
-__device__ __forceinline__ void gemm_phase(PG8_LAS unsigned char* lds, const Gemm g, const Sched& S, const Epi& E) {
-    int tid_ = threadIdx.x; asm volatile("" : "+v"(tid_)); const int tid = tid_, wid = __builtin_amdgcn_readfirstlane(tid >> 6), lane = tid & 63, wr = wid >> 2, wc = wid & 3, fr = lane & 15, fq = lane >> 4;
+__device__ __forceinline__ void gemm_phase(PG8_LAS unsigned char* lds, const Gemm g, const Sched& S, const Epi& E, const int wid_in) {
+    int lane_; asm volatile("v_mbcnt_lo_u32_b32 %0, -1, 0\n\tv_mbcnt_hi_u32_b32 %0, -1, %0" : "=v"(lane_)); const int wid = wid_in, lane = lane_, tid = wid * 64 + lane, wr = wid >> 2, wc = wid & 3, fr = lane & 15, fq = lane >> 4;
     const int K = g.K, nt = K / BK;
     unsigned voffA[2], voffB[2];
 #pragma unroll
@@ -264,6 +279,8 @@
 __device__ __forceinline__ float bflo(unsigned w) { return __uint_as_float(w << 16); }
 __device__ __forceinline__ float bfhi(unsigned w) { return __uint_as_float(w & 0xffff0000u); }
 __device__ __forceinline__ float fexp2(float x) { return __builtin_amdgcn_exp2f(x); }
+__device__ __forceinline__ int lane_id_opaque() { int l_; asm volatile("v_mbcnt_lo_u32_b32 %0, -1, 0\n\tv_mbcnt_hi_u32_b32 %0, -1, %0" : "=v"(l_)); return l_; }
+#define LDS_BARRIER() do { asm volatile("s_waitcnt lgkmcnt(0)" ::: "memory"); __builtin_amdgcn_s_barrier(); asm volatile("" ::: "memory"); } while (0)
 __device__ __forceinline__ void lds_wait() { asm volatile("s_waitcnt lgkmcnt(0)" ::: "memory"); }
 __device__ __forceinline__ s16x4 tr_read(const LAS unsigned char* p) { return __builtin_bit_cast(s16x4, __builtin_amdgcn_ds_read_tr16_b64_v4i16((LAS s16x4*)p)); }
 __device__ __forceinline__ f32x4 mfma16(bf16x8 a, bf16x8 b, f32x4 c) { return __builtin_amdgcn_mfma_f32_16x16x32_bf16(a, b, c, 0, 0, 0); }
@@ -337,98 +354,139 @@
 struct Src { const bf16_t* kb; const bf16_t* vb; int stride; int dil; int roff; };
 
 template <int QG, int MODE>
+__device__ __forceinline__ void flash_tile(LAS unsigned char* lds, const int buf, const int k0, const int tag, const int dil, const bf16x8 (&qf)[QG][2], f32x4 (&o)[QG][4], float (&m)[QG], float (&l)[QG],
+                                           const int qc, const int qcw_min, const int qcw_max, const int maxrel, const LAS unsigned* selp, const LAS unsigned* wunp,
+                                           const float (&invl)[QG], LAS float* impw, const bool imp_acc, const LAS float* lut, float& carryB, const int lane) {
+    const int g = lane >> 4, i16 = lane & 15;
+    bool skip = (k0 > qcw_max) || (maxrel != 0x7fffffff && k0 + 63 < qcw_min - maxrel);
+    if (tag >= 0) { const unsigned w = wunp[tag >> 5]; if (!((w >> (tag & 31)) & 1u)) skip = true; }
+    if (MODE & 4) skip = false;
+    if (!skip) {
+        const LAS unsigned char* Ks = lds + (buf ? L_K1 : L_K0);
+        const LAS unsigned char* Vs = lds + (buf ? L_V1 : L_V0);
+        bool allowed = true;
+        if (tag >= 0) { const unsigned w = selp[tag >> 5]; allowed = ((w >> (tag & 31)) & 1u) != 0u; }
+        float impA[4] = {0.f, 0.f, 0.f, 0.f}, impB[4] = {0.f, 0.f, 0.f, 0.f};
+        const int dl_ = qcw_min - (k0 + 63), dh_ = qcw_max - k0;
+        bool uni = (k0 >= 0) && (dl_ >= 0) && (maxrel == 0x7fffffff || dh_ <= maxrel);
+        if (MODE & 1) uni = uni && (t5_bucket(dl_ * dil) == t5_bucket(dh_ * dil));
+        const unsigned uni_di = (unsigned)(dl_ * dil) < (unsigned)(LUTN - 1) ? (unsigned)(dl_ * dil) : (unsigned)(LUTN - 1);
+#pragma unroll
+        for (int qg = 0; qg < QG; ++qg) {
+            bf16x8 kf[4][2];
+#pragma unroll
+            for (int kt = 0; kt < 4; ++kt)
+#pragma unroll
+                for (int ks = 0; ks < 2; ++ks) kf[kt][ks] = *(const LAS bf16x8*)(Ks + (16 * kt + i16) * KP + ks * 64 + g * 16);
+            __builtin_amdgcn_sched_barrier(0);
+            f32x4 s[4];
+#pragma unroll
+            for (int kt = 0; kt < 4; ++kt) { s[kt] = (f32x4){0.f, 0.f, 0.f, 0.f};
+#pragma unroll
+                for (int ks = 0; ks < 2; ++ks) s[kt] = mfma16(kf[kt][ks], qf[qg][ks], s[kt]); }
+            bf16x8 vfr[4][2];
+            if (!(MODE & 2)) {
+#pragma unroll
+                for (int dt = 0; dt < 4; ++dt)
+#pragma unroll
+                    for (int s2 = 0; s2 < 2; ++s2) { const LAS unsigned char* vp = Vs + (32 * s2 + 4 * g + (i16 >> 2)) * KP + (16 * dt + 4 * (i16 & 3)) * 2;
+                        const s16x4 lo = tr_read(vp), hi = tr_read(vp + 16 * KP);
+                        vfr[dt][s2] = (bf16x8){lo[0], lo[1], lo[2], lo[3], hi[0], hi[1], hi[2], hi[3]}; }
+            }
+            __builtin_amdgcn_sched_barrier(0);
+            float mx = -INFINITY;
+            if (uni) {
+                float lb = 0.f;
+                if (MODE & 1) lb = lut[qg * LUTN + uni_di];
+                const float lanebias = allowed ? lb : -INFINITY;
+#pragma unroll
+                for (int kt = 0; kt < 4; ++kt)
+#pragma unroll
+                    for (int r = 0; r < 4; ++r) { const float sc = __builtin_fmaf(s[kt][r], LOG2E, lanebias); s[kt][r] = sc; mx = fmaxf(mx, sc); }
+            } else {
+                float bv[4][4];
+#pragma unroll
+                for (int kt = 0; kt < 4; ++kt)
+#pragma unroll
+                    for (int r = 0; r < 4; ++r) { bv[kt][r] = 0.f;
+                        if (MODE & 1) { const int rel = qc - (k0 + 16 * kt + 4 * g + r); unsigned di = (unsigned)(rel * dil); di = di < (unsigned)(LUTN - 1) ? di : (unsigned)(LUTN - 1); bv[kt][r] = lut[qg * LUTN + di]; } }
+                if (MODE & 1) __builtin_amdgcn_sched_barrier(0);
+#pragma unroll
+                for (int kt = 0; kt < 4; ++kt)
+#pragma unroll
+                    for (int r = 0; r < 4; ++r) { const int kc = k0 + 16 * kt + 4 * g + r; const int rel = qc - kc;
+                        const bool ok = allowed && ((unsigned)rel <= (unsigned)maxrel) && (kc >= 0);
+                        float sc = __builtin_fmaf(s[kt][r], LOG2E, bv[kt][r]);
+                        sc = ok ? sc : -INFINITY; s[kt][r] = sc; mx = fmaxf(mx, sc); }
+            }
+            mx = fmaxf(mx, __shfl_xor(mx, 16)); mx = fmaxf(mx, __shfl_xor(mx, 32));
+            const float mnew = fmaxf(m[qg], mx); const float alpha = fexp2(m[qg] - mnew); m[qg] = mnew;
+            float rs = 0.f;
+#pragma unroll
+            for (int kt = 0; kt < 4; ++kt)
+#pragma unroll
+                for (int r = 0; r < 4; ++r) { const float p = fexp2(s[kt][r] - mnew); s[kt][r] = p; rs += p; }
+            rs += __shfl_xor(rs, 16); rs += __shfl_xor(rs, 32);
+            l[qg] = l[qg] * alpha + rs;
+            if (MODE & 4) {
+#pragma unroll
+                for (int kt = 0; kt < 4; ++kt) { impA[kt] += ((s[kt][0] + s[kt][1]) + (s[kt][2] + s[kt][3])) * invl[qg]; impB[kt] += s[kt][3] * invl[qg]; }
+            }
+            if (!(MODE & 2)) {
+#pragma unroll
+                for (int dt = 0; dt < 4; ++dt) o[qg][dt] = o[qg][dt] * alpha;
+                bf16x8 pf[2];
+#pragma unroll
+                for (int s2 = 0; s2 < 2; ++s2) { u32x4 w; w.x = cvtpk(s[2 * s2][0], s[2 * s2][1]); w.y = cvtpk(s[2 * s2][2], s[2 * s2][3]); w.z = cvtpk(s[2 * s2 + 1][0], s[2 * s2 + 1][1]); w.w = cvtpk(s[2 * s2 + 1][2], s[2 * s2 + 1][3]);
+                    pf[s2] = __builtin_bit_cast(bf16x8, w); }
+#pragma unroll
+                for (int dt = 0; dt < 4; ++dt)
+#pragma unroll
+                    for (int s2 = 0; s2 < 2; ++s2) o[qg][dt] = mfma16(vfr[dt][s2], pf[s2], o[qg][dt]);
+            }
+            if (QG > 1) asm volatile("" ::: "memory");
+        }
+        if (MODE & 4) {
+            const int srcl = (lane + 48) & 63;
+#pragma unroll
+            for (int kt = 0; kt < 4; ++kt) { const float pb = (kt == 0) ? carryB : impB[kt == 0 ? 0 : kt - 1];
+                const float x0 = __shfl(pb, srcl), x1 = __shfl(impB[kt], srcl); const float add = (g == 0) ? x0 : x1;
+                const int J = 4 * ((k0 >> 4) + kt) + g; const float prevv = imp_acc ? impw[i16 * 128 + J] : 0.f; impw[i16 * 128 + J] = prevv + impA[kt] + add; }
+            carryB = impB[3];
+        }
+    }
+}
+
+template <int QG, int MODE>
 __device__ __forceinline__ void flash_run(LAS unsigned char* lds, const Src S, const int ntiles, const bf16x8 (&qf)[QG][2], f32x4 (&o)[QG][4], float (&m)[QG], float (&l)[QG],
                                           const int qc, const int qcw_min, const int qcw_max, const int maxrel, const LAS unsigned* selp, const LAS unsigned* wunp,
                                           const float (&invl)[QG], LAS float* impw, const bool imp_acc, const int lutslot, const int lane, const int tid) {
     const LAS int* tl = (const LAS int*)(lds + L_TL);
     const LAS float* lut = (const LAS float*)(lds + L_LUT) + lutslot * LUTN;
     const int srow = tid >> 3, sch = tid & 7;
-    const int g = lane >> 4, i16 = lane & 15;
-    u32x4 kreg = {0, 0, 0, 0}, vreg = {0, 0, 0, 0};
+    u32x4 kr0 = {0, 0, 0, 0}, vr0 = {0, 0, 0, 0}, kr1 = {0, 0, 0, 0}, vr1 = {0, 0, 0, 0};
     float carryB = 0.f;
-#define FL_ISSUE(i) do { int c_ = tl[2 * (i)] + srow; c_ = c_ < 0 ? 0 : c_; const size_t off_ = (size_t)(c_ * S.dil + S.roff) * S.stride + sch * 8; \
-        kreg = *(const u32x4*)(S.kb + off_); if (!(MODE & 2)) vreg = *(const u32x4*)(S.vb + off_); } while (0)
-#define FL_COMMIT(b) do { *(LAS u32x4*)(lds + ((b) ? L_K1 : L_K0) + srow * KP + sch * 16) = kreg; if (!(MODE & 2)) *(LAS u32x4*)(lds + ((b) ? L_V1 : L_V0) + srow * KP + sch * 16) = vreg; } while (0)
-    __syncthreads();
-    if (ntiles > 0) { FL_ISSUE(0); FL_COMMIT(0); }
-    __syncthreads();
-    for (int i = 0; i < ntiles; ++i) {
-        if (i + 1 < ntiles) FL_ISSUE(i + 1);
-        const int k0 = tl[2 * i], tag = tl[2 * i + 1];
-        bool skip = (k0 > qcw_max) || (maxrel != 0x7fffffff && k0 + 63 < qcw_min - maxrel);
-        if (tag >= 0) { const unsigned w = wunp[tag >> 5]; if (!((w >> (tag & 31)) & 1u)) skip = true; }
-        if (MODE & 4) skip = false;
-        if (!skip) {
-            const LAS unsigned char* Ks = lds + ((i & 1) ? L_K1 : L_K0);
-            const LAS unsigned char* Vs = lds + ((i & 1) ? L_V1 : L_V0);
-            bool allowed = true;
-            if (tag >= 0) { const unsigned w = selp[tag >> 5]; allowed = ((w >> (tag & 31)) & 1u) != 0u; }
-            bf16x8 kf[4][2];
-#pragma unroll
-            for (int kt = 0; kt < 4; ++kt)
-#pragma unroll
-                for (int ks = 0; ks < 2; ++ks) kf[kt][ks] = *(const LAS bf16x8*)(Ks + (16 * kt + i16) * KP + ks * 64 + g * 16);
-            float impA[4] = {0.f, 0.f, 0.f, 0.f}, impB[4] = {0.f, 0.f, 0.f, 0.f};
-#pragma unroll
-            for (int qg = 0; qg < QG; ++qg) {
-                f32x4 s[4];
-#pragma unroll
-                for (int kt = 0; kt < 4; ++kt) { s[kt] = (f32x4){0.f, 0.f, 0.f, 0.f};
-#pragma unroll
-                    for (int ks = 0; ks < 2; ++ks) s[kt] = mfma16(kf[kt][ks], qf[qg][ks], s[kt]); }
-                float mx = -1e30f;
-#pragma unroll
-                for (int kt = 0; kt < 4; ++kt)
-#pragma unroll
-                    for (int r = 0; r < 4; ++r) { const int kc = k0 + 16 * kt + 4 * g + r; const int rel = qc - kc;
-                        const bool ok = allowed && ((unsigned)rel <= (unsigned)maxrel) && (kc >= 0);
-                        float sc = s[kt][r] * LOG2E;
-                        if (MODE & 1) { unsigned di = (unsigned)(rel * S.dil); di = di < (unsigned)(LUTN - 1) ? di : (unsigned)(LUTN - 1); sc += lut[qg * LUTN + di]; }
-                        sc = ok ? sc : -1e30f; s[kt][r] = sc; mx = fmaxf(mx, sc); }
-                mx = fmaxf(mx, __shfl_xor(mx, 16)); mx = fmaxf(mx, __shfl_xor(mx, 32));
-                const float mnew = fmaxf(m[qg], mx); const float alpha = fexp2(m[qg] - mnew); m[qg] = mnew;
-                float rs = 0.f;
-#pragma unroll
-                for (int kt = 0; kt < 4; ++kt)
-#pragma unroll
-                    for (int r = 0; r < 4; ++r) { const float p = (s[kt][r] > -5e29f) ? fexp2(s[kt][r] - mnew) : 0.f; s[kt][r] = p; rs += p; }
-                rs += __shfl_xor(rs, 16); rs += __shfl_xor(rs, 32);
-                l[qg] = l[qg] * alpha + rs;
-                if (MODE & 4) {
-#pragma unroll
-                    for (int kt = 0; kt < 4; ++kt) { impA[kt] += ((s[kt][0] + s[kt][1]) + (s[kt][2] + s[kt][3])) * invl[qg]; impB[kt] += s[kt][3] * invl[qg]; }
-                }
-                if (!(MODE & 2)) {
-#pragma unroll
-                    for (int dt = 0; dt < 4; ++dt) o[qg][dt] = o[qg][dt] * alpha;
-                    bf16x8 pf[2];
-#pragma unroll
-                    for (int s2 = 0; s2 < 2; ++s2) { u32x4 w; w.x = cvtpk(s[2 * s2][0], s[2 * s2][1]); w.y = cvtpk(s[2 * s2][2], s[2 * s2][3]); w.z = cvtpk(s[2 * s2 + 1][0], s[2 * s2 + 1][1]); w.w = cvtpk(s[2 * s2 + 1][2], s[2 * s2 + 1][3]);
-                        pf[s2] = __builtin_bit_cast(bf16x8, w); }
-#pragma unroll
-                    for (int dt = 0; dt < 4; ++dt)
-#pragma unroll
-                        for (int s2 = 0; s2 < 2; ++s2) { const LAS unsigned char* vp = Vs + (32 * s2 + 4 * g + (i16 >> 2)) * KP + (16 * dt + 4 * (i16 & 3)) * 2;
-                            const s16x4 lo = tr_read(vp), hi = tr_read(vp + 16 * KP);
-                            const bf16x8 vf = {lo[0], lo[1], lo[2], lo[3], hi[0], hi[1], hi[2], hi[3]};
-                            o[qg][dt] = mfma16(vf, pf[s2], o[qg][dt]); }
-                }
-                if (QG > 1) asm volatile("" ::: "memory");
-            }
-            if (MODE & 4) {
-                const int srcl = (lane + 48) & 63;
-#pragma unroll
-                for (int kt = 0; kt < 4; ++kt) { const float pb = (kt == 0) ? carryB : impB[kt == 0 ? 0 : kt - 1];
-                    const float x0 = __shfl(pb, srcl), x1 = __shfl(impB[kt], srcl); const float add = (g == 0) ? x0 : x1;
-                    const int J = 4 * ((k0 >> 4) + kt) + g; const float prevv = imp_acc ? impw[i16 * 128 + J] : 0.f; impw[i16 * 128 + J] = prevv + impA[kt] + add; }
-                carryB = impB[3];
-            }
-        }
-        if (i + 1 < ntiles) FL_COMMIT((i + 1) & 1);
-        __syncthreads();
+#define FL_ISSUE(i, KR, VR) do { int c_ = tl[2 * (i)] + srow; c_ = c_ < 0 ? 0 : c_; const size_t off_ = (size_t)(c_ * S.dil + S.roff) * S.stride + sch * 8; \
+        KR = *(const u32x4*)(S.kb + off_); if (!(MODE & 2)) VR = *(const u32x4*)(S.vb + off_); } while (0)
+#define FL_COMMIT(b, KR, VR) do { *(LAS u32x4*)(lds + ((b) ? L_K1 : L_K0) + srow * KP + sch * 16) = KR; if (!(MODE & 2)) *(LAS u32x4*)(lds + ((b) ? L_V1 : L_V0) + srow * KP + sch * 16) = VR; } while (0)
+#define FL_TILE(i, b) flash_tile<QG, MODE>(lds, b, tl[2 * (i)], tl[2 * (i) + 1], S.dil, qf, o, m, l, qc, qcw_min, qcw_max, maxrel, selp, wunp, invl, impw, imp_acc, lut, carryB, lane)
+    LDS_BARRIER();
+    if (ntiles > 0) { FL_ISSUE(0, kr0, vr0); if (ntiles > 1) FL_ISSUE(1, kr1, vr1); FL_COMMIT(0, kr0, vr0); }
+    LDS_BARRIER();
+    for (int i = 0; i < ntiles; i += 2) {
+        if (i + 2 < ntiles) FL_ISSUE(i + 2, kr0, vr0);
+        FL_TILE(i, 0);
+        if (i + 1 < ntiles) FL_COMMIT(1, kr1, vr1);
+        LDS_BARRIER();
+        if (i + 1 >= ntiles) break;
+        if (i + 3 < ntiles) FL_ISSUE(i + 3, kr1, vr1);
+        FL_TILE(i + 1, 1);
+        if (i + 2 < ntiles) FL_COMMIT(0, kr0, vr0);
+        LDS_BARRIER();
     }
 #undef FL_ISSUE
 #undef FL_COMMIT
+#undef FL_TILE
 }
 
 template <int QG> __device__ __forceinline__ void flash_init(f32x4 (&o)[QG][4], float (&m)[QG], float (&l)[QG]) {
@@ -682,10 +740,19 @@
     f32x4 acc[8];
 #pragma unroll
     for (int h = 0; h < 8; ++h) acc[h] = (f32x4){0.f, 0.f, 0.f, 0.f};
-    for (int ks = 0; ks < 64; ++ks) {
-        const bf16x8 bfrag = *(const bf16x8*)(src + (size_t)(ks >> 1) * INP + (ks & 1) * 32);
-#pragma unroll
-        for (int h = 0; h < 8; ++h) { const bf16x8 af = *(const bf16x8*)(w1t + (size_t)(16 * h + i16) * 2048 + 32 * ks + 8 * g); acc[h] = mfma16(af, bfrag, acc[h]); }
+    const bf16_t* w1l = w1t + (size_t)i16 * 2048 + 8 * g;
+#pragma unroll 1
+    for (int ks = 0; ks < 64; ks += 2) {
+        bf16x8 bq[2], af[2][8];
+#pragma unroll
+        for (int u = 0; u < 2; ++u) { bq[u] = *(const bf16x8*)(src + (size_t)(ks >> 1) * INP + u * 32);
+#pragma unroll
+            for (int h = 0; h < 8; ++h) af[u][h] = *(const bf16x8*)(w1l + (size_t)(16 * h) * 2048 + 32 * (ks + u)); }
+        __builtin_amdgcn_sched_barrier(0);
+#pragma unroll
+        for (int u = 0; u < 2; ++u)
+#pragma unroll
+            for (int h = 0; h < 8; ++h) acc[h] = mfma16(af[u][h], bq[u], acc[h]);
     }
     bf16x8 pf[4];
 #pragma unroll
@@ -832,14 +899,14 @@
 __global__ void __launch_bounds__(NTHREADS) fwd_megakernel(Params P) {
     extern __shared__ __attribute__((aligned(16))) unsigned char lds_raw[];
     LAS unsigned char* lds = (LAS unsigned char*)lds_raw;
-    int tid0 = threadIdx.x;
+    int wave0 = __builtin_amdgcn_readfirstlane((int)threadIdx.x >> 6);
     unsigned char* ws0 = P.ws;
     volatile LAS unsigned* bst = (volatile LAS unsigned*)(lds + LDS_BYTES - 64);
     if (threadIdx.x < 2) bst[threadIdx.x] = 0u;
     __syncthreads();
     (void)xcd_barrier_post((unsigned*)(P.ws + WS_CTL) + 4096, bst);
 #define GRID_BAR() do { XcdBarrier b_; b_.bar = (unsigned*)(ws0 + WS_CTL) + 4096; b_.x = xb_xcc_id(); b_.st = (volatile LAS unsigned*)(lds + LDS_BYTES - 64); xcd_barrier(b_); } while (0)
-    { const int tid = tid0, lane = tid & 63, wave = __builtin_amdgcn_readfirstlane(tid >> 6);
+    { const int wave = wave0, lane = lane_id_opaque(), tid = wave * 64 + lane;
 
 #ifndef SKIP_P0
     p0_prologue(P, lds, tid, lane, wave);
@@ -849,8 +916,8 @@
 
 #pragma unroll 1
     for (int layer = 0; layer < DEPTH; ++layer) {
-        asm volatile("" : "+v"(tid0), "+s"(ws0));
-        const int tid = tid0, lane = tid & 63, wave = __builtin_amdgcn_readfirstlane(tid >> 6);
+        asm volatile("" : "+s"(wave0), "+s"(ws0));
+        const int wave = wave0, lane = lane_id_opaque(), tid = wave * 64 + lane;
         const int G = gridDim.x, gw = blockIdx.x * NWAVES + wave, NGW = G * NWAVES;
         unsigned char* ws = ws0;
         unsigned* ctl = (unsigned*)(ws + WS_CTL);
@@ -861,50 +928,66 @@
         { pg8::Gemm gm{(const pg8::bf16_t*)(ws + WS_XB), (const pg8::bf16_t*)(ws + WS_WIN + layer * SZ_WIN), MROWS, INP, DM};
           pg8::StaticOrder S; S.init(MROWS, INP, G, (int)blockIdx.x);
           pg8::EpiScaleBf16 E{(pg8::bf16_t*)(ws + WS_PROJ), INP, (const float*)(ws + WS_SSP)};
-          pg8::gemm_phase<pg8::EpiScaleBf16, pg8::StaticOrder, true, true>(lds, gm, S, E); }
+          pg8::gemm_phase<pg8::EpiScaleBf16, pg8::StaticOrder, true, true>(lds, gm, S, E, wave); }
         GRID_BAR();
 #ifndef SKIP_CMP
         for (int it = gw; it < 384 + 512; it += NGW) { if (it < 384) item_compress(P, layer, it, lane); else item_kmean(P, it - 384, lane); }
 #endif
 #ifndef SKIP_MIXA
-        for (;;) { const int u = next_unit(ctl + 64 * (layer * 2 + 0), lds, tid); if (u >= 1536) break; unit_mixA(P, lds, u, tid, lane, wave); }
+#ifdef DUP_P2A
+        for (int rep_ = 0; rep_ < 2; ++rep_)
+        for (;;) { const int u = next_unit(ctl + 64 * (layer * 2 + 0 + 8 * rep_), lds, tid); if (u >= 1536) break; const int ln_ = lane_id_opaque(); unit_mixA(P, lds, u, wave * 64 + ln_, ln_, wave); }
+#else
+        for (;;) { const int u = next_unit(ctl + 64 * (layer * 2 + 0), lds, tid); if (u >= 1536) break; const int ln_ = lane_id_opaque(); unit_mixA(P, lds, u, wave * 64 + ln_, ln_, wave); }
+#endif
 #endif
         GRID_BAR();
         for (int r = gw; r < MROWS; r += NGW) item_combineA(P, r, lane);
+#ifdef DUP_P2B
+        for (int rep_ = 0; rep_ < 2; ++rep_)
+        for (;;) { const int u = next_unit(ctl + 64 * (layer * 2 + 1 + 8 * rep_), lds, tid); if (u >= 384 + 1024) break;
+#else
         for (;;) { const int u = next_unit(ctl + 64 * (layer * 2 + 1), lds, tid); if (u >= 384 + 1024) break;
+#endif
             if (u < 384) {
 #ifndef SKIP_NSA
-                unit_nsa(P, lds, (u % 6) / 3, (u % 6) % 3, 63 - u / 6, tid, lane, wave);
+                { const int ln_ = lane_id_opaque(); unit_nsa(P, lds, (u % 6) / 3, (u % 6) % 3, 63 - u / 6, wave * 64 + ln_, ln_, wave); }
 #endif
             } else { const int v = u - 384;
 #ifndef SKIP_MOBA
-                unit_moba(P, lds, (v % 16) / 8, (v % 16) % 8, 63 - v / 16, tid, lane, wave);
+                { const int ln_ = lane_id_opaque(); unit_moba(P, lds, (v % 16) / 8, (v % 16) % 8, 63 - v / 16, wave * 64 + ln_, ln_, wave); }
 #endif
             } }
         GRID_BAR();
         { pg8::Gemm gm{(const pg8::bf16_t*)(ws + WS_O), (const pg8::bf16_t*)(ws + WS_WOUT + layer * SZ_WOUT), MROWS, DM, DM};
           pg8::StaticOrder S; S.init(MROWS, DM, G, (int)blockIdx.x);
           pg8::EpiResid E{xbase, (float*)(ws + WS_X), (pg8::bf16_t*)(ws + WS_XB), (float*)(ws + WS_SSP)};
-          pg8::gemm_phase<pg8::EpiResid, pg8::StaticOrder, true, true>(lds, gm, S, E); }
+          pg8::gemm_phase<pg8::EpiResid, pg8::StaticOrder, true, true>(lds, gm, S, E, wave); }
         GRID_BAR();
         { pg8::Gemm gm{(const pg8::bf16_t*)(ws + WS_XB), (const pg8::bf16_t*)(ws + WS_WUP + layer * SZ_WUP), MROWS, UPW, DM};
           pg8::StaticOrder S; S.init(MROWS, UPW, G, (int)blockIdx.x);
           pg8::EpiScaleBf16 E{(pg8::bf16_t*)(ws + WS_U), UPW, (const float*)(ws + WS_SSP)};
-          pg8::gemm_phase<pg8::EpiScaleBf16, pg8::StaticOrder, true, true>(lds, gm, S, E); }
+#ifdef DUP_G3
+          pg8::gemm_phase<pg8::EpiScaleBf16, pg8::StaticOrder, true, true>(lds, gm, S, E, wave);
+#endif
+          pg8::gemm_phase<pg8::EpiScaleBf16, pg8::StaticOrder, true, true>(lds, gm, S, E, wave); }
         GRID_BAR();
 #ifndef SKIP_CONV
         phase_conv(P, layer, tid);
+#ifdef DUP_CONV
+        phase_conv(P, layer, tid);
+#endif
 #endif
         GRID_BAR();
         { pg8::Gemm gm{(const pg8::bf16_t*)(ws + WS_ACT), (const pg8::bf16_t*)(ws + WS_WDN + layer * SZ_WDN), MROWS, DM, DFF};
           pg8::StaticOrder S; S.init(MROWS, DM, G, (int)blockIdx.x);
           pg8::EpiResid E{(const float*)(ws + WS_X), (float*)(ws + WS_X), (pg8::bf16_t*)(ws + WS_XB), (float*)(ws + WS_SSP)};
-          pg8::gemm_phase<pg8::EpiResid, pg8::StaticOrder, true, true>(lds, gm, S, E); }
+          pg8::gemm_phase<pg8::EpiResid, pg8::StaticOrder, true, true>(lds, gm, S, E, wave); }
         GRID_BAR();
     }
-    const int tid = tid0, lane = tid & 63, wave = __builtin_amdgcn_readfirstlane(tid >> 6);
+    const int wave = wave0, lane = lane_id_opaque();
     const int G = gridDim.x, gw = blockIdx.x * NWAVES + wave, NGW = G * NWAVES;
-    unsigned char* ws = ws0; (void)tid; (void)G;
+    unsigned char* ws = ws0; (void)G;
     for (int mrow = gw; mrow < MROWS; mrow += NGW) {
         const f32x4* xr = (const f32x4*)((const float*)(ws + WS_X) + (size_t)mrow * DM) + lane; const f32x4* gr = (const f32x4*)P.norm_final + lane;
         f32x4 v[8]; float s = 0.f;
```

Result: faster. 12.74 ms (-4.7%).
